# Optimization experiments

Measured on AMD Instinct MI355X. Metric: run time of the kernel, lower is better.

Reference implementation:

```python
"""One inference step of a hybrid diffusion / flow-matching backbone (2 post-norm DeepNorm layers).

Each layer = [parallel-branch token-mixer sub-layer] then [squared-ReLU MLP sub-layer], both adaLN-modulated
(shift, scale, gate from SiLU(cond) through a per-layer linear map) and combined as x <- LayerNorm(alpha*x + gate*f(x')).
The token-mixer sub-layer has ONE combined input projection whose columns are partitioned among four mixers and
four per-channel branch gates:
  A: multi-head latent attention (low-rank q / kv latents, decoupled rotary key), 4 heads
  B: bidirectional multi-scale retention in chunkwise-recurrent form (one scan per direction), 4 heads
  C: windowed GQA (|i-j| <= 128) with per-head sink logit, banded 128-blocks, 4 q / 2 kv heads
  D: GQA with per-head RMS-normalised q/k, 4 q / 2 kv heads, dense, 128-query blocks
Each branch is projected to D_MODEL, merged with sigmoid gates, then one output projection.
Latent tokens use 2-D axial rotary positions (row = t // GRID_W, column = t % GRID_W); context tokens carry no position.

Inputs:
  x_prompt (BATCH, SEQ, D_MODEL)            context tokens of new requests (group i)
  x_sample (DEC_BATCH, DEC_SEQ, D_MODEL)    noisy latent tokens (group ii)
  cache_mla_ckv (DEC_BATCH, DEPTH, PAST_LEN, MLA_KV_RANK)
  cache_mla_kpe (DEC_BATCH, DEPTH, PAST_LEN, MLA_ROPE)
  cache_win_k / cache_win_v (DEC_BATCH, DEPTH, PAST_LEN, WIN_KV_HEADS, HEAD_DIM)
  cache_gqa_k / cache_gqa_v (DEC_BATCH, DEPTH, PAST_LEN, GQA_KV_HEADS, HEAD_DIM)
  state_ret_fwd / state_ret_bwd (DEC_BATCH, DEPTH, RET_HEADS, RET_DK, RET_DV)
  c (DEC_BATCH, D_MODEL) conditioning, c_ctx (D_MODEL,) learned context conditioning, then weights.
Output tuple:
  (y_prompt (BATCH, SEQ, D_MODEL), y_sample (DEC_BATCH, DEC_SEQ, D_MODEL),
   new_mla_ckv (BATCH, DEPTH, SEQ, MLA_KV_RANK), new_mla_kpe (BATCH, DEPTH, SEQ, MLA_ROPE),
   new_win_k, new_win_v (BATCH, DEPTH, SEQ, WIN_KV_HEADS, HEAD_DIM),
   new_gqa_k, new_gqa_v (BATCH, DEPTH, SEQ, GQA_KV_HEADS, HEAD_DIM),
   new_ret_fwd, new_ret_bwd (BATCH, DEPTH, RET_HEADS, RET_DK, RET_DV))
"""
import jax, jax.numpy as jnp
from jax import lax
import numpy as np

D_MODEL = 1024
BATCH = 32
SEQ = 256
DEPTH = 2
DEC_BATCH = 4
DEC_SEQ = 2048
PAST_LEN = 256

GRID_W = 64
BLOCK = 128
WINDOW = 128
ROPE_BASE = 10000.0
NORM_EPS = 1e-6
NEG_INF = -1e30

N_BRANCH = 4
BRANCH_W = D_MODEL // N_BRANCH
HEAD_DIM = 64

MLA_HEADS = BRANCH_W // HEAD_DIM
MLA_NOPE = HEAD_DIM
MLA_ROPE = HEAD_DIM // 2
MLA_V = HEAD_DIM
MLA_Q_RANK = BRANCH_W
MLA_KV_RANK = BRANCH_W // 2
MLA_SCALE = (MLA_NOPE + MLA_ROPE) ** -0.5

RET_HEADS = BRANCH_W // HEAD_DIM
RET_DK = HEAD_DIM
RET_DV = HEAD_DIM

WIN_HEADS = BRANCH_W // HEAD_DIM
WIN_KV_HEADS = WIN_HEADS // 2
WIN_GROUP = WIN_HEADS // WIN_KV_HEADS

GQA_HEADS = BRANCH_W // HEAD_DIM
GQA_KV_HEADS = GQA_HEADS // 2
GQA_GROUP = GQA_HEADS // GQA_KV_HEADS

ATT_SCALE = HEAD_DIM ** -0.5
D_FF = 4 * D_MODEL
ALPHA = (2.0 * DEPTH) ** 0.25
BETA = (8.0 * DEPTH) ** -0.25

IN_SIZES = (MLA_Q_RANK, MLA_KV_RANK, MLA_ROPE,
            RET_HEADS * RET_DK, RET_HEADS * RET_DK, RET_HEADS * RET_DV, RET_HEADS * RET_DV,
            WIN_HEADS * HEAD_DIM, WIN_KV_HEADS * HEAD_DIM, WIN_KV_HEADS * HEAD_DIM,
            GQA_HEADS * HEAD_DIM, GQA_KV_HEADS * HEAD_DIM, GQA_KV_HEADS * HEAD_DIM,
            N_BRANCH * D_MODEL)
IN_DIM = sum(IN_SIZES)


def _rmsnorm(x, g):
    xf = x.astype(jnp.float32)
    y = xf * lax.rsqrt(jnp.mean(xf * xf, -1, keepdims=True) + NORM_EPS)
    return (y * g.astype(jnp.float32)).astype(x.dtype)


def _layernorm(x, g, b):
    xf = x.astype(jnp.float32)
    mu = jnp.mean(xf, -1, keepdims=True)
    var = jnp.mean(jnp.square(xf - mu), -1, keepdims=True)
    y = (xf - mu) * lax.rsqrt(var + NORM_EPS) * g.astype(jnp.float32) + b.astype(jnp.float32)
    return y.astype(x.dtype)


def _axial_rope(t, rot_dim):
    rows = t // GRID_W
    row = jnp.repeat(jnp.arange(rows, dtype=jnp.float32), GRID_W)
    col = (jnp.arange(t) % GRID_W).astype(jnp.float32)
    n_freq = rot_dim // 4
    inv = ROPE_BASE ** (-jnp.arange(n_freq, dtype=jnp.float32) / n_freq)
    ang = jnp.concatenate([row[:, None] * inv, col[:, None] * inv], axis=-1)
    return jnp.cos(ang), jnp.sin(ang)


def _apply_rope(x, cos, sin):
    half = x.shape[-1] // 2
    x1, x2 = x[..., :half], x[..., half:]
    c = cos[None, :, None, :].astype(x.dtype)
    s = sin[None, :, None, :].astype(x.dtype)
    return jnp.concatenate([x1 * c - x2 * s, x1 * s + x2 * c], axis=-1)


def _softmax(s, sink):
    if sink is None:
        return jax.nn.softmax(s, axis=-1)
    sink = sink.astype(jnp.float32)
    m = jnp.maximum(jnp.max(s, -1, keepdims=True), sink)
    e = jnp.exp(s - m)
    return e / (jnp.sum(e, -1, keepdims=True) + jnp.exp(sink - m))


def _dense_attention(q, k, v, sink=None):
    b, t, kh, g, dq = q.shape
    dv = v.shape[-1]
    nb = t // BLOCK
    qb = jnp.moveaxis(q.reshape(b, nb, BLOCK, kh, g, dq), 1, 0)
    sink_b = None if sink is None else sink[None, :, :, None, None]

    def one_block(qblk):
        s = jnp.einsum('bqkgd,bskd->bkgqs', qblk, k).astype(jnp.float32)
        p = _softmax(s, sink_b).astype(v.dtype)
        return jnp.einsum('bkgqs,bskd->bqkgd', p, v)

    o = lax.map(one_block, qb)
    return jnp.moveaxis(o, 0, 1).reshape(b, t, kh, g, dv)


def _banded_attention(q, k, v, k_ctx, v_ctx, sink):
    b, t, kh, g, d = q.shape
    nb = t // BLOCK
    pad = ((0, 0), (BLOCK, BLOCK), (0, 0), (0, 0))

    def band(a):
        ap = jnp.pad(a, pad).reshape(b, nb + 2, BLOCK, kh, a.shape[-1])
        return jnp.concatenate([ap[:, :-2], ap[:, 1:-1], ap[:, 2:]], axis=2)

    kb, vb = band(k), band(v)
    qb = q.reshape(b, nb, BLOCK, kh, g, d)
    qpos = jnp.arange(nb)[:, None] * BLOCK + jnp.arange(BLOCK)[None, :]
    kpos = jnp.arange(nb)[:, None] * BLOCK - BLOCK + jnp.arange(3 * BLOCK)[None, :]
    valid = ((jnp.abs(qpos[:, :, None] - kpos[:, None, :]) <= WINDOW)
             & (kpos[:, None, :] >= 0) & (kpos[:, None, :] < t))
    s_loc = jnp.einsum('bnqkgd,bnskd->bnkgqs', qb, kb).astype(jnp.float32)
    s_loc = jnp.where(valid[None, :, None, None], s_loc, NEG_INF)
    s_ctx = jnp.einsum('bnqkgd,bskd->bnkgqs', qb, k_ctx).astype(jnp.float32)
    p = _softmax(jnp.concatenate([s_loc, s_ctx], -1), sink[None, None, :, :, None, None]).astype(v.dtype)
    nl = 3 * BLOCK
    o = (jnp.einsum('bnkgqs,bnskd->bnqkgd', p[..., :nl], vb)
         + jnp.einsum('bnkgqs,bskd->bnqkgd', p[..., nl:], v_ctx))
    return o.reshape(b, t, kh, g, v.shape[-1])


def _retention_dir(q, k, v, log_gamma, s0, strict):
    b, t, h, dk = q.shape
    dv = v.shape[-1]
    nc = t // BLOCK
    lg = log_gamma.astype(jnp.float32)
    idx = jnp.arange(BLOCK, dtype=jnp.float32)
    diff = idx[:, None] - idx[None, :]
    mask = (diff > 0) if strict else (diff >= 0)
    dmat = jnp.where(mask[None], jnp.exp(jnp.maximum(diff, 0.0)[None] * lg[:, None, None]), 0.0)
    q_dec = jnp.exp((idx[:, None] + 1.0) * lg[None, :])
    k_dec = jnp.exp((BLOCK - 1.0 - idx)[:, None] * lg[None, :])
    c_dec = jnp.exp(BLOCK * lg)

    def chunks(a):
        return jnp.moveaxis(a.astype(jnp.float32).reshape(b, nc, BLOCK, h, a.shape[-1]), 1, 0)

    def step(state, inp):
        qc, kc, vc = inp
        att = jnp.einsum('bihd,bjhd->bhij', qc, kc) * dmat
        intra = jnp.einsum('bhij,bjhe->bihe', att, vc)
        inter = jnp.einsum('bihd,bhde->bihe', qc, state) * q_dec[None, :, :, None]
        state = (state * c_dec[None, :, None, None]
                 + jnp.einsum('bjhd,bjhe->bhde', kc * k_dec[None, :, :, None], vc))
        return state, intra + inter

    s_fin, o = lax.scan(step, s0.astype(jnp.float32), (chunks(q), chunks(k), chunks(v)))
    return jnp.moveaxis(o, 0, 1).reshape(b, t, h, dv), s_fin


def _bi_retention(q, k, v, lg_f, lg_b, s0_f, s0_b):
    o_f, s_f = _retention_dir(q, k, v, lg_f, s0_f, False)
    o_b, s_b = _retention_dir(q[:, ::-1], k[:, ::-1], v[:, ::-1], lg_b, s0_b, True)
    return o_f + o_b[:, ::-1], s_f, s_b


def _retention_out(o, gate, gain):
    mu = jnp.mean(o, -1, keepdims=True)
    var = jnp.mean(jnp.square(o - mu), -1, keepdims=True)
    y = ((o - mu) * lax.rsqrt(var + NORM_EPS)).reshape(o.shape[0], o.shape[1], -1) * gain.astype(jnp.float32)
    return jax.nn.silu(gate) * y.astype(gate.dtype)


def _project(h, lp):
    b, t, _ = h.shape
    split_at = np.cumsum(IN_SIZES)[:-1].tolist()
    (q_lat, kv_lat, k_pe, rq, rk, rv, rg, wq, wk, wv, gq, gk, gv, gates) = jnp.split(h @ lp['w_in'], split_at, axis=-1)
    qa = (_rmsnorm(q_lat, lp['mla_q_norm']) @ lp['mla_w_uq']).reshape(b, t, MLA_HEADS, MLA_NOPE + MLA_ROPE)
    return dict(
        a_q_nope=qa[..., :MLA_NOPE], a_q_pe=qa[..., MLA_NOPE:],
        a_ckv=_rmsnorm(kv_lat, lp['mla_kv_norm']), a_k_pe=k_pe,
        b_q=rq.reshape(b, t, RET_HEADS, RET_DK),
        b_k=rk.reshape(b, t, RET_HEADS, RET_DK) * (RET_DK ** -0.5),
        b_v=rv.reshape(b, t, RET_HEADS, RET_DV), b_g=rg,
        c_q=wq.reshape(b, t, WIN_HEADS, HEAD_DIM),
        c_k=wk.reshape(b, t, WIN_KV_HEADS, HEAD_DIM),
        c_v=wv.reshape(b, t, WIN_KV_HEADS, HEAD_DIM),
        d_q=_rmsnorm(gq.reshape(b, t, GQA_HEADS, HEAD_DIM), lp['gqa_q_norm']),
        d_k=_rmsnorm(gk.reshape(b, t, GQA_KV_HEADS, HEAD_DIM), lp['gqa_k_norm']),
        d_v=gv.reshape(b, t, GQA_KV_HEADS, HEAD_DIM),
        gates=gates)


def _mla_keys(ckv, k_pe, lp):
    b, s, _ = ckv.shape
    k_nope = (ckv @ lp['mla_w_uk']).reshape(b, s, MLA_HEADS, MLA_NOPE)
    v = (ckv @ lp['mla_w_uv']).reshape(b, s, MLA_HEADS, MLA_V)
    k = jnp.concatenate([k_nope, jnp.broadcast_to(k_pe[:, :, None, :], (b, s, MLA_HEADS, MLA_ROPE))], -1)
    return k, v


def _merge(outs, gates, lp):
    terms = [jax.nn.sigmoid(gates[..., i * D_MODEL:(i + 1) * D_MODEL]) * (o @ lp['w_branch'][i])
             for i, o in enumerate(outs)]
    return (terms[0] + terms[1] + terms[2] + terms[3]) @ lp['w_o']


def _context_mixer(h, lp):
    p = _project(h, lp)
    b, t, _ = h.shape
    ka, va = _mla_keys(p['a_ckv'], p['a_k_pe'], lp)
    qa = jnp.concatenate([p['a_q_nope'], p['a_q_pe']], -1) * MLA_SCALE
    o_a = _dense_attention(qa[:, :, :, None, :], ka, va)
    zeros = jnp.zeros((b, RET_HEADS, RET_DK, RET_DV), jnp.float32)
    o_b, s_f, s_b = _bi_retention(p['b_q'], p['b_k'], p['b_v'], jax.nn.log_sigmoid(lp['ret_decay_fwd']),
                                  jax.nn.log_sigmoid(lp['ret_decay_bwd']), zeros, zeros)
    o_b = _retention_out(o_b, p['b_g'], lp['ret_gn_gain'])
    sink = lp['win_sink'].reshape(WIN_KV_HEADS, WIN_GROUP)
    qc = p['c_q'].reshape(b, t, WIN_KV_HEADS, WIN_GROUP, HEAD_DIM) * ATT_SCALE
    o_c = _dense_attention(qc, p['c_k'], p['c_v'], sink)
    qd = p['d_q'].reshape(b, t, GQA_KV_HEADS, GQA_GROUP, HEAD_DIM) * ATT_SCALE
    o_d = _dense_attention(qd, p['d_k'], p['d_v'])
    y = _merge([o_a.reshape(b, t, -1), o_b, o_c.reshape(b, t, -1), o_d.reshape(b, t, -1)], p['gates'], lp)
    ctx_state = (p['a_ckv'], p['a_k_pe'], p['c_k'], p['c_v'], p['d_k'], p['d_v'],
                 s_f.astype(h.dtype), s_b.astype(h.dtype))
    return y, ctx_state


def _latent_mixer(h, lp, ckv_c, kpe_c, kc_c, vc_c, kd_c, vd_c, sf_c, sb_c):
    p = _project(h, lp)
    b, t, _ = h.shape
    cos_a, sin_a = _axial_rope(t, MLA_ROPE)
    cos_h, sin_h = _axial_rope(t, HEAD_DIM)
    q_pe = _apply_rope(p['a_q_pe'], cos_a, sin_a)
    k_pe = _apply_rope(p['a_k_pe'][:, :, None, :], cos_a, sin_a)[:, :, 0]
    ka, va = _mla_keys(jnp.concatenate([p['a_ckv'], ckv_c], 1), jnp.concatenate([k_pe, kpe_c], 1), lp)
    qa = jnp.concatenate([p['a_q_nope'], q_pe], -1) * MLA_SCALE
    o_a = _dense_attention(qa[:, :, :, None, :], ka, va)
    o_b, _, _ = _bi_retention(p['b_q'], p['b_k'], p['b_v'], jax.nn.log_sigmoid(lp['ret_decay_fwd']),
                              jax.nn.log_sigmoid(lp['ret_decay_bwd']), sf_c, sb_c)
    o_b = _retention_out(o_b, p['b_g'], lp['ret_gn_gain'])
    sink = lp['win_sink'].reshape(WIN_KV_HEADS, WIN_GROUP)
    qc = _apply_rope(p['c_q'], cos_h, sin_h).reshape(b, t, WIN_KV_HEADS, WIN_GROUP, HEAD_DIM) * ATT_SCALE
    kc = _apply_rope(p['c_k'], cos_h, sin_h)
    o_c = _banded_attention(qc, kc, p['c_v'], kc_c, vc_c, sink)
    qd = _apply_rope(p['d_q'], cos_h, sin_h).reshape(b, t, GQA_KV_HEADS, GQA_GROUP, HEAD_DIM) * ATT_SCALE
    kd = jnp.concatenate([_apply_rope(p['d_k'], cos_h, sin_h), kd_c], 1)
    vd = jnp.concatenate([p['d_v'], vd_c], 1)
    o_d = _dense_attention(qd, kd, vd)
    return _merge([o_a.reshape(b, t, -1), o_b, o_c.reshape(b, t, -1), o_d.reshape(b, t, -1)], p['gates'], lp)


def _layer(x, cond, lp, mixer_fn):
    mod = jax.nn.silu(cond) @ lp['w_ada'] + lp['b_ada']
    sh1, sc1, g1, sh2, sc2, g2 = jnp.split(mod[:, None, :], 6, axis=-1)
    y, extra = mixer_fn(x * (1 + sc1) + sh1)
    x = _layernorm(ALPHA * x + g1 * y, lp['ln1_g'], lp['ln1_b'])
    h = x * (1 + sc2) + sh2
    f = jnp.square(jax.nn.relu(h @ lp['w_up'])) @ lp['w_down']
    x = _layernorm(ALPHA * x + g2 * f, lp['ln2_g'], lp['ln2_b'])
    return x, extra


def setup_inputs(seed: int = 0) -> dict:
    key = jax.random.key(seed)
    ks = iter(jax.random.split(key, 40))

    def nrm(shape, scale):
        return scale * jax.random.normal(next(ks), shape, jnp.float32)

    base_logit = jnp.log(2.0 ** (5.0 + jnp.arange(RET_HEADS, dtype=jnp.float32)) - 1.0)
    return {
        'x_prompt': nrm((BATCH, SEQ, D_MODEL), 1.0),
        'x_sample': nrm((DEC_BATCH, DEC_SEQ, D_MODEL), 1.0),
        'cache_mla_ckv': nrm((DEC_BATCH, DEPTH, PAST_LEN, MLA_KV_RANK), 1.0),
        'cache_mla_kpe': nrm((DEC_BATCH, DEPTH, PAST_LEN, MLA_ROPE), 1.0),
        'cache_win_k': nrm((DEC_BATCH, DEPTH, PAST_LEN, WIN_KV_HEADS, HEAD_DIM), 1.0),
        'cache_win_v': nrm((DEC_BATCH, DEPTH, PAST_LEN, WIN_KV_HEADS, HEAD_DIM), 1.0),
        'cache_gqa_k': nrm((DEC_BATCH, DEPTH, PAST_LEN, GQA_KV_HEADS, HEAD_DIM), 1.0),
        'cache_gqa_v': nrm((DEC_BATCH, DEPTH, PAST_LEN, GQA_KV_HEADS, HEAD_DIM), 1.0),
        'state_ret_fwd': nrm((DEC_BATCH, DEPTH, RET_HEADS, RET_DK, RET_DV), 0.5),
        'state_ret_bwd': nrm((DEC_BATCH, DEPTH, RET_HEADS, RET_DK, RET_DV), 0.5),
        'c': nrm((DEC_BATCH, D_MODEL), 1.0),
        'c_ctx': nrm((D_MODEL,), 1.0),
        'w_ada': nrm((DEPTH, D_MODEL, 6 * D_MODEL), 0.5 * D_MODEL ** -0.5),
        'b_ada': nrm((DEPTH, 6 * D_MODEL), 0.1),
        'w_in': nrm((DEPTH, D_MODEL, IN_DIM), D_MODEL ** -0.5),
        'mla_q_norm': 1.0 + nrm((DEPTH, MLA_Q_RANK), 0.02),
        'mla_w_uq': nrm((DEPTH, MLA_Q_RANK, MLA_HEADS * (MLA_NOPE + MLA_ROPE)), MLA_Q_RANK ** -0.5),
        'mla_kv_norm': 1.0 + nrm((DEPTH, MLA_KV_RANK), 0.02),
        'mla_w_uk': nrm((DEPTH, MLA_KV_RANK, MLA_HEADS * MLA_NOPE), MLA_KV_RANK ** -0.5),
        'mla_w_uv': nrm((DEPTH, MLA_KV_RANK, MLA_HEADS * MLA_V), MLA_KV_RANK ** -0.5),
        'ret_decay_fwd': base_logit + nrm((DEPTH, RET_HEADS), 0.1),
        'ret_decay_bwd': base_logit + nrm((DEPTH, RET_HEADS), 0.1),
        'ret_gn_gain': 1.0 + nrm((DEPTH, RET_HEADS * RET_DV), 0.02),
        'win_sink': nrm((DEPTH, WIN_HEADS), 0.5),
        'gqa_q_norm': 1.0 + nrm((DEPTH, HEAD_DIM), 0.02),
        'gqa_k_norm': 1.0 + nrm((DEPTH, HEAD_DIM), 0.02),
        'w_branch': nrm((DEPTH, N_BRANCH, BRANCH_W, D_MODEL), BETA * BRANCH_W ** -0.5),
        'w_o': nrm((DEPTH, D_MODEL, D_MODEL), BETA * D_MODEL ** -0.5),
        'ln1_g': 1.0 + nrm((DEPTH, D_MODEL), 0.02),
        'ln1_b': nrm((DEPTH, D_MODEL), 0.02),
        'w_up': nrm((DEPTH, D_MODEL, D_FF), D_MODEL ** -0.5),
        'w_down': nrm((DEPTH, D_FF, D_MODEL), BETA * D_FF ** -0.5),
        'ln2_g': 1.0 + nrm((DEPTH, D_MODEL), 0.02),
        'ln2_b': nrm((DEPTH, D_MODEL), 0.02),
    }


def reference(x_prompt, x_sample, cache_mla_ckv, cache_mla_kpe, cache_win_k, cache_win_v, cache_gqa_k,
              cache_gqa_v, state_ret_fwd, state_ret_bwd, c, c_ctx, w_ada, b_ada, w_in, mla_q_norm, mla_w_uq,
              mla_kv_norm, mla_w_uk, mla_w_uv, ret_decay_fwd, ret_decay_bwd, ret_gn_gain, win_sink, gqa_q_norm,
              gqa_k_norm, w_branch, w_o, ln1_g, ln1_b, w_up, w_down, ln2_g, ln2_b):
    layers = [dict(w_ada=w_ada[l], b_ada=b_ada[l], w_in=w_in[l], mla_q_norm=mla_q_norm[l], mla_w_uq=mla_w_uq[l],
                   mla_kv_norm=mla_kv_norm[l], mla_w_uk=mla_w_uk[l], mla_w_uv=mla_w_uv[l],
                   ret_decay_fwd=ret_decay_fwd[l], ret_decay_bwd=ret_decay_bwd[l], ret_gn_gain=ret_gn_gain[l],
                   win_sink=win_sink[l], gqa_q_norm=gqa_q_norm[l], gqa_k_norm=gqa_k_norm[l],
                   w_branch=w_branch[l], w_o=w_o[l], ln1_g=ln1_g[l], ln1_b=ln1_b[l], w_up=w_up[l],
                   w_down=w_down[l], ln2_g=ln2_g[l], ln2_b=ln2_b[l]) for l in range(DEPTH)]

    xp = x_prompt
    ctx_states = []
    for l in range(DEPTH):
        lp = layers[l]
        xp, st = _layer(xp, c_ctx[None, :], lp, lambda hh, lp=lp: _context_mixer(hh, lp))
        ctx_states.append(st)
    y_prompt = xp
    new_mla_ckv = jnp.stack([s[0] for s in ctx_states], axis=1)
    new_mla_kpe = jnp.stack([s[1] for s in ctx_states], axis=1)
    new_win_k = jnp.stack([s[2] for s in ctx_states], axis=1)
    new_win_v = jnp.stack([s[3] for s in ctx_states], axis=1)
    new_gqa_k = jnp.stack([s[4] for s in ctx_states], axis=1)
    new_gqa_v = jnp.stack([s[5] for s in ctx_states], axis=1)
    new_ret_fwd = jnp.stack([s[6] for s in ctx_states], axis=1)
    new_ret_bwd = jnp.stack([s[7] for s in ctx_states], axis=1)

    xs = x_sample
    for l in range(DEPTH):
        lp = layers[l]

        def mix(hh, lp=lp, l=l):
            return _latent_mixer(hh, lp, cache_mla_ckv[:, l], cache_mla_kpe[:, l], cache_win_k[:, l],
                                 cache_win_v[:, l], cache_gqa_k[:, l], cache_gqa_v[:, l],
                                 state_ret_fwd[:, l], state_ret_bwd[:, l]), None

        xs, _ = _layer(xs, c, lp, mix)
    y_sample = xs

    return (y_prompt, y_sample, new_mla_ckv, new_mla_kpe, new_win_k, new_win_v, new_gqa_k, new_gqa_v,
            new_ret_fwd, new_ret_bwd)
```

## Files before the change

kernel.hip:

```cpp
#define SINGLE_LAUNCH 1
#include <hip/hip_runtime.h>
#include <hip/hip_cooperative_groups.h>
#include <cstdio>
#include <cstdint>
namespace cg = cooperative_groups;

namespace pg8 {
#define PG8_LAS __attribute__((address_space(3)))
typedef unsigned short bf16_t;
typedef short bf16x8 __attribute__((ext_vector_type(8)));
typedef float f32x4 __attribute__((ext_vector_type(4)));
typedef unsigned u32x4 __attribute__((ext_vector_type(4)));
constexpr int BM = 256, BK = 64, HALF = 128, HTB = HALF * BK * 2  , STAGE_BYTES = 8 * HTB, NXCD = 8, WGM = 8;

__host__ __device__ __forceinline__ int lds_byte(int r, int c) { const int st = (r >> 4) * 2 + (c >> 5), rr = r & 15, cc = c & 31, ob = rr * 64 + cc * 2; return st * 1024 + (ob ^ (((ob >> 9) & 1) << 5)); }
__host__ __device__ __forceinline__ void stage_rc(int b, int& R, int& C) { const int st = b / 1024, sb = b % 1024, swz = sb ^ (((sb >> 9) & 1) << 5); R = (st >> 1) * 16 + swz / 64; C = (st & 1) * 32 + (swz % 64) / 2; }
__host__ __device__ __forceinline__ int perm32(int rho) { const int n = rho >> 4, i = rho & 15; return 8 * (i >> 2) + 4 * n + (i & 3); }


struct Unit { int pm, pn; };
struct Gemm { const bf16_t* A; const bf16_t* Bt; int M, N, K; int lda; int agt; size_t ago; };
__device__ __forceinline__ const char* uni_ptr(const char* p) { const unsigned long long v = (unsigned long long)p; const unsigned lo = __builtin_amdgcn_readfirstlane((unsigned)v), hi = __builtin_amdgcn_readfirstlane((unsigned)(v >> 32)); return (const char*)(((unsigned long long)hi << 32) | lo); }

struct StaticOrder {
    int nM, nN, nwg, G, c;
    __host__ __device__ void init(int M, int N, int G_, int c_) { nM = M / BM; nN = N / BM; nwg = nM * nN; G = G_; c = c_; }
    __host__ __device__ bool next(int i, Unit& u) const {
        const long L = (long)i * G + c; if (L >= nwg) return false;
        int wgid = (int)L; { const int q = nwg / NXCD, r = nwg % NXCD, xcd = wgid % NXCD, off = wgid / NXCD; wgid = (xcd < r ? xcd * (q + 1) : r * (q + 1) + (xcd - r) * q) + off; }
        const int nig = WGM * nN, gid = wgid / nig, fm = gid * WGM, gsz = (nM - fm) < WGM ? (nM - fm) : WGM;
        u.pm = fm + ((wgid % nig) % gsz); u.pn = (wgid % nig) / gsz; return true;
    }
    __device__ __forceinline__ void a_ready(const Unit&) const {}
    __device__ __forceinline__ void done(const Unit&) const {}
};
__device__ __forceinline__ unsigned cvt_pk_bf16(float lo, float hi) { unsigned r; asm volatile("v_cvt_pk_bf16_f32 %0, %1, %2" : "=v"(r) : "v"(lo), "v"(hi)); return r; }
template <class Epi, class Sched, bool ALIGN_EPI = false, bool SP2 = false>
__device__ __forceinline__ void gemm_phase(PG8_LAS unsigned char* lds, const Gemm g, const Sched& S, const Epi& E) {
    int tid_l = threadIdx.x; asm volatile("" : "+v"(tid_l)); const int tid = tid_l, wid = __builtin_amdgcn_readfirstlane(tid >> 6), lane = tid & 63, wr = wid >> 2, wc = wid & 3, fr = lane & 15, fq = lane >> 4;
    const int K = g.K, nt = K / BK;
    unsigned voffA[2], voffB[2];
#pragma unroll
    for (int i = 0; i < 2; ++i) { int R, C; stage_rc(tid * 16 + i * 8192, R, C); const int Rb = Epi::PERM ? ((R & ~31) + perm32(R & 31)) : R;
        voffA[i] = (unsigned)(R * g.lda + C) * 2u; voffB[i] = (unsigned)(Rb * K + C) * 2u; }
    const size_t kstep = (size_t)(BK * 2);
    const size_t hstepB = (size_t)HALF * K * 2, hstepA = (size_t)HALF * g.lda * 2;
    const size_t tstepB = 2 * hstepB, tstepA = 2 * hstepA;
    const unsigned ldsw = (unsigned)wid * 1024u;
    const int aoff = lds_byte(wr * 64 + fr, fq * 8), boff = lds_byte(wc * 32 + fr, fq * 8);
#define PG8_SA(b, h) (((b) * 2 + (h)) * HTB)
#define PG8_SB(b, h) ((4 + (b) * 2 + (h)) * HTB)
#define PG8_STAGE(bufoff, gbase, voff) do { _Pragma("unroll") for (int _i = 0; _i < 2; ++_i) \
        __builtin_amdgcn_global_load_lds((const unsigned*)(uni_ptr((const char*)(gbase)) + (voff)[_i]), (PG8_LAS unsigned*)(lds + (bufoff) + ldsw + _i * 8192), 16, 0, 0); } while (0)
#define PG8_LDA(dst, b, h) do { _Pragma("unroll") for (int m = 0; m < 4; ++m) _Pragma("unroll") for (int k = 0; k < 2; ++k) dst[m][k] = *(const PG8_LAS bf16x8*)(lds + PG8_SA(b, h) + aoff + m * 2048 + k * 1024); } while (0)
#define PG8_LDB(dst, b, h) do { _Pragma("unroll") for (int n = 0; n < 2; ++n) _Pragma("unroll") for (int k = 0; k < 2; ++k) dst[n][k] = *(const PG8_LAS bf16x8*)(lds + PG8_SB(b, h) + boff + n * 2048 + k * 1024); } while (0)
#define PG8_MMA(ai, bj, At, Bt) do { __builtin_amdgcn_s_setprio(1); _Pragma("unroll") for (int m = 0; m < 4; ++m) _Pragma("unroll") for (int n = 0; n < 2; ++n) _Pragma("unroll") for (int k = 0; k < 2; ++k) \
        acc[ai][bj][m][n] = __builtin_amdgcn_mfma_f32_16x16x32_bf16(Bt[n][k], At[m][k], acc[ai][bj][m][n], 0, 0, 0); __builtin_amdgcn_s_setprio(0); } while (0)
#define PG8_WAIT_V(n) asm volatile("s_waitcnt vmcnt(" #n ")" ::: "memory")
#define PG8_WAIT_L(n) asm volatile("s_waitcnt lgkmcnt(" #n ")" ::: "memory")
#define PG8_BAR __builtin_amdgcn_s_barrier()
#define PG8_SCHED __builtin_amdgcn_sched_barrier(0)
    Unit cur, nxt; int ui = 0;
    if (!S.next(0, cur)) return;
    f32x4 acc[2][2][4][2];
#pragma unroll
    for (int a = 0; a < 2; ++a)
#pragma unroll
        for (int b = 0; b < 2; ++b)
#pragma unroll
            for (int m = 0; m < 4; ++m)
#pragma unroll
                for (int n = 0; n < 2; ++n) acc[a][b][m][n] = (f32x4){0.f, 0.f, 0.f, 0.f};
    bf16x8 At[4][2], B0[2][2], B1[2][2];
    const char* cA = (const char*)g.A + (size_t)cur.pm * tstepA + (size_t)(cur.pn / g.agt) * g.ago; const char* cB = (const char*)g.Bt + (size_t)cur.pn * tstepB;
    S.a_ready(cur);
    if constexpr (SP2) {
        PG8_STAGE(PG8_SB(0, 0), cB, voffB); PG8_STAGE(PG8_SB(0, 1), cB + hstepB, voffB); PG8_STAGE(PG8_SA(0, 0), cA, voffA); PG8_STAGE(PG8_SA(0, 1), cA + hstepA, voffA);
        if (wr == 1) PG8_BAR;
        PG8_WAIT_V(2); PG8_BAR;
        PG8_STAGE(PG8_SB(1, 0), cB + kstep, voffB); PG8_STAGE(PG8_SA(1, 0), cA + kstep, voffA); PG8_STAGE(PG8_SB(1, 1), cB + hstepB + kstep, voffB);
        PG8_WAIT_V(6); PG8_BAR;
    } else {
        PG8_STAGE(PG8_SB(0, 0), cB, voffB); PG8_STAGE(PG8_SA(0, 0), cA, voffA); PG8_STAGE(PG8_SB(0, 1), cB + hstepB, voffB); PG8_STAGE(PG8_SA(0, 1), cA + hstepA, voffA);
        if (wr == 1) PG8_BAR;
        PG8_WAIT_V(4); PG8_BAR;
        PG8_STAGE(PG8_SB(1, 0), cB + kstep, voffB); PG8_STAGE(PG8_SA(1, 0), cA + kstep, voffA); PG8_STAGE(PG8_SB(1, 1), cB + hstepB + kstep, voffB);
        PG8_WAIT_V(6); PG8_BAR;
    }
    for (;;) {
        const bool has_next = S.next(ui + 1, nxt);
        const char* nA = has_next ? (const char*)g.A + (size_t)nxt.pm * tstepA + (size_t)(nxt.pn / g.agt) * g.ago : cA; const char* nB = has_next ? (const char*)g.Bt + (size_t)nxt.pn * tstepB : cB;
        for (int t = 0; t < nt; t += 2) {
            const bool last = (t == nt - 2);
            const char* a1 = cA + (size_t)(t + 1) * kstep;
            const char* a2 = last ? nA : cA + (size_t)(t + 2) * kstep; const char* b2 = last ? nB : cB + (size_t)(t + 2) * kstep;
            const char* a3 = a2 + kstep; const char* b3 = b2 + kstep;
            if (last && has_next) S.a_ready(nxt);
            if constexpr (SP2) {
            PG8_LDB(B0, 0, 0); PG8_LDB(B1, 0, 1); PG8_SCHED; PG8_LDA(At, 0, 0); PG8_STAGE(PG8_SA(1, 1), a1 + hstepA, voffA);
            PG8_WAIT_V(8); PG8_WAIT_L(0); PG8_BAR; PG8_MMA(0, 0, At, B0); PG8_MMA(0, 1, At, B1); PG8_BAR; PG8_SCHED;
            PG8_LDA(At, 0, 1); PG8_STAGE(PG8_SB(0, 0), b2, voffB); PG8_STAGE(PG8_SB(0, 1), b2 + hstepB, voffB); PG8_STAGE(PG8_SA(0, 0), a2, voffA);
            PG8_WAIT_V(8); PG8_WAIT_L(0); PG8_BAR; PG8_MMA(1, 0, At, B0); PG8_MMA(1, 1, At, B1); PG8_BAR; PG8_SCHED;
            PG8_LDB(B0, 1, 0); PG8_LDB(B1, 1, 1); PG8_SCHED; PG8_LDA(At, 1, 0); PG8_STAGE(PG8_SA(0, 1), a2 + hstepA, voffA);
            PG8_WAIT_V(8); PG8_WAIT_L(0); PG8_BAR; PG8_MMA(0, 0, At, B0); PG8_MMA(0, 1, At, B1); PG8_BAR; PG8_SCHED;
            PG8_LDA(At, 1, 1); PG8_STAGE(PG8_SB(1, 0), b3, voffB); PG8_STAGE(PG8_SB(1, 1), b3 + hstepB, voffB); PG8_STAGE(PG8_SA(1, 0), a3, voffA);
            PG8_WAIT_V(8); PG8_WAIT_L(0); PG8_BAR; PG8_MMA(1, 0, At, B0); PG8_MMA(1, 1, At, B1); PG8_BAR; PG8_SCHED;
            } else {
            PG8_LDB(B0, 0, 0); PG8_SCHED; PG8_LDA(At, 0, 0); PG8_STAGE(PG8_SA(1, 1), a1 + hstepA, voffA);
            PG8_WAIT_L(8); PG8_BAR; PG8_WAIT_L(0); PG8_MMA(0, 0, At, B0); PG8_BAR; PG8_SCHED;
            PG8_LDB(B1, 0, 1); PG8_STAGE(PG8_SB(0, 0), b2, voffB);
            PG8_BAR; PG8_WAIT_L(0); PG8_MMA(0, 1, At, B1); PG8_BAR;
            PG8_LDA(At, 0, 1); PG8_STAGE(PG8_SA(0, 0), a2, voffA);
            PG8_BAR; PG8_WAIT_L(0); PG8_MMA(1, 0, At, B0); PG8_BAR; PG8_SCHED;
            PG8_STAGE(PG8_SB(0, 1), b2 + hstepB, voffB);
            PG8_WAIT_V(6); PG8_BAR; PG8_MMA(1, 1, At, B1); PG8_BAR;
            PG8_LDB(B0, 1, 0); PG8_SCHED; PG8_LDA(At, 1, 0); PG8_STAGE(PG8_SA(0, 1), a2 + hstepA, voffA);
            PG8_WAIT_L(8); PG8_BAR; PG8_WAIT_L(0); PG8_MMA(0, 0, At, B0); PG8_BAR; PG8_SCHED;
            PG8_LDB(B1, 1, 1); PG8_STAGE(PG8_SB(1, 0), b3, voffB);
            PG8_BAR; PG8_WAIT_L(0); PG8_MMA(0, 1, At, B1); PG8_BAR;
            PG8_LDA(At, 1, 1); PG8_STAGE(PG8_SA(1, 0), a3, voffA);
            PG8_BAR; PG8_WAIT_L(0); PG8_MMA(1, 0, At, B0); PG8_BAR; PG8_SCHED;
            PG8_STAGE(PG8_SB(1, 1), b3 + hstepB, voffB);
            PG8_WAIT_V(6); PG8_BAR; PG8_MMA(1, 1, At, B1); PG8_BAR;
            }
        }
        if constexpr (ALIGN_EPI) { if (wr == 0) PG8_BAR; }
        if constexpr (!Epi::AFTER_DRAIN) { E(acc, cur, wr, wc, fr, fq); S.done(cur); }
        if (!has_next) break;
#pragma unroll
        for (int a = 0; a < 2; ++a)
#pragma unroll
            for (int b = 0; b < 2; ++b)
#pragma unroll
                for (int m = 0; m < 4; ++m)
#pragma unroll
                    for (int n = 0; n < 2; ++n) acc[a][b][m][n] = (f32x4){0.f, 0.f, 0.f, 0.f};
        cur = nxt; cA = nA; cB = nB; ++ui;
        if constexpr (ALIGN_EPI) { if (wr == 1) PG8_BAR; }
    }
    PG8_WAIT_V(0);
    if constexpr (!ALIGN_EPI) { if (wr == 0) PG8_BAR; }
    PG8_BAR;
    if constexpr (Epi::AFTER_DRAIN) { E.fused(acc, cur, wr, wc, fr, fq, lds, wid, lane); S.done(cur); }
#undef PG8_SA
#undef PG8_SB
#undef PG8_STAGE
#undef PG8_LDA
#undef PG8_LDB
#undef PG8_MMA
#undef PG8_WAIT_V
#undef PG8_WAIT_L
#undef PG8_BAR
#undef PG8_SCHED
}
}

#define LAS __attribute__((address_space(3)))
typedef unsigned short bf16;
typedef short bf16x8 __attribute__((ext_vector_type(8)));
typedef float f32x4 __attribute__((ext_vector_type(4)));
typedef unsigned u32x4 __attribute__((ext_vector_type(4)));
typedef unsigned u32x2 __attribute__((ext_vector_type(2)));

constexpr int NTHR = 512, NWAVES = 8, GRID = 256;
constexpr int M = 16384, MCTX = 8192, D = 1024, FF = 4096;
constexpr int IN_DIM = 6560, NPROJ = 2560, NGATE = 4096, NIN = NPROJ + NGATE;
constexpr int MKV = 17408;
constexpr int MKVP = 18432;
constexpr float EPS = 1e-6f, ALPHA = 1.4142135623730951f, MLA_SCALE = 0.10206207261596575f * 1.4426950408889634f  , LOG2_BASE = 13.287712379549449f;
constexpr int LDS_BYTES = 147456;

#ifndef REPMASK
#define REPMASK 0
#endif
#define NREP(kind) (((REPMASK >> (kind)) & 1) ? 2 : 1)
constexpr size_t MiB = 1u << 20;
constexpr size_t WS_MOD = 0;
constexpr size_t WS_SSQ = 256 * 1024, WS_SSKV = 512 * 1024;
constexpr size_t WS_CTR = 768 * 1024;
constexpr size_t WS_XBAR = 832 * 1024;
constexpr size_t WS_CACHE = 1 * MiB, CACHE_L = 1280 * 1024;
constexpr size_t CA_KPE = 0, CA_WK = 64 * 1024, CA_WV = 320 * 1024, CA_GK = 576 * 1024, CA_GV = 832 * 1024;
constexpr size_t WS_WIN = 4 * MiB, WS_WUQ = 17 * MiB, WS_WUKV = 17 * MiB + 256 * 1024, WS_WB = 18 * MiB, WS_WO4 = 20 * MiB, WS_WUP = 28 * MiB, WS_WDN = 36 * MiB;
constexpr size_t WS_B = 44 * MiB;
constexpr size_t WS_C = 108 * MiB;
constexpr size_t C_QL = 0, C_RQ = 8 * MiB, C_RK = 16 * MiB, C_RV = 24 * MiB, C_RG = 32 * MiB, C_WQ = 40 * MiB, C_WKV = 48 * MiB, C_GQ = 56 * MiB, C_GKV = 64 * MiB;
constexpr size_t C_CKV = 72 * MiB, C_KPE = 77 * MiB, C_QA = 78 * MiB, C_KN = 90 * MiB, C_VA = 99 * MiB;
constexpr size_t C_RVT = C_RV, C_MVT = C_VA, C_RKT = 108 * MiB, C_WVT = 116 * MiB, C_GVT = 120 * MiB;
static_assert(C_VA + (size_t)MKVP * 256 * 2 <= 128 * MiB && C_KN + (size_t)MKVP * 256 * 2 <= C_VA && C_CKV + (size_t)MKVP * 128 * 2 <= C_KPE, "region C");
constexpr size_t O_Y = 0, O_CKV = 16777216, O_KPE = 18874368, O_WK = 19398656, O_WV = 21495808, O_GK = 23592960, O_GV = 25690112, O_RF = 27787264, O_RB = 28835840;

struct Args { const float* in[34]; float* out; unsigned char* ws; int ph_lo, ph_hi; };
typedef const __attribute__((address_space(4))) Args& KARGS;
__device__ __forceinline__ const __attribute__((address_space(4))) Args* ka_fresh() { const __attribute__((address_space(4))) Args* p = (const __attribute__((address_space(4))) Args*)__builtin_amdgcn_kernarg_segment_ptr(); asm volatile("" : "+s"(p)); return p; }

__device__ __forceinline__ unsigned pk2(float lo, float hi) { unsigned r; asm("v_cvt_pk_bf16_f32 %0, %1, %2" : "=v"(r) : "v"(lo), "v"(hi)); return r; }
__device__ __forceinline__ unsigned f2bf(float f) { return pk2(f, 0.f) & 0xffffu; }
__device__ __forceinline__ float bflo(unsigned u) { return __builtin_bit_cast(float, u << 16); }
__device__ __forceinline__ float bfhi(unsigned u) { return __builtin_bit_cast(float, u & 0xffff0000u); }
__device__ __forceinline__ u32x4 pk8(const f32x4& a, const f32x4& b) { u32x4 w; w.x = pk2(a[0], a[1]); w.y = pk2(a[2], a[3]); w.z = pk2(b[0], b[1]); w.w = pk2(b[2], b[3]); return w; }
__device__ __forceinline__ void st_t8(bf16* T, size_t ld, int col0, int row, const f32x4& v0, const f32x4& v1) {
    bf16* p = T + (size_t)col0 * ld + row;
    const unsigned w0 = pk2(v0[0], v0[1]), w1 = pk2(v0[2], v0[3]), w2 = pk2(v1[0], v1[1]), w3 = pk2(v1[2], v1[3]);
    p[0] = (bf16)w0; p[ld] = (bf16)(w0 >> 16); p[2 * ld] = (bf16)w1; p[3 * ld] = (bf16)(w1 >> 16);
    p[4 * ld] = (bf16)w2; p[5 * ld] = (bf16)(w2 >> 16); p[6 * ld] = (bf16)w3; p[7 * ld] = (bf16)(w3 >> 16);
}
__device__ __forceinline__ float sigmoidf_(float x) { return 1.f / (1.f + __expf(-x)); }
__device__ __forceinline__ float sin_turns(float t) { return __builtin_amdgcn_sinf(t); }
__device__ __forceinline__ float cos_turns(float t) { return __builtin_amdgcn_cosf(t); }
__device__ __forceinline__ float rope_turns(float p, int j, float inv_nf) { const float a = p * __builtin_amdgcn_exp2f(-(float)j * inv_nf * LOG2_BASE) * 0.15915494309189535f; return a - floorf(a); }


struct EpiBase { static constexpr bool PERM = true, AFTER_DRAIN = false; };

struct EpiProj : EpiBase {
    unsigned char* ws; float* out; int l;
    const float *gq_lat, *gkv_lat, *gqn, *gkn;
    __device__ __forceinline__ void operator()(const f32x4 (&acc)[2][2][4][2], const pg8::Unit& u, int wr, int wc, int fr_, int fq_) const {
        int fr = fr_, fq = fq_; asm volatile("" : "+v"(fr), "+v"(fq));
        unsigned char* C = ws + WS_C;
        const int pn = u.pn;
        const bool isctx = u.pm < (MCTX / 256);
#pragma unroll
        for (int ai = 0; ai < 2; ++ai)
#pragma unroll
            for (int m = 0; m < 4; ++m) {
                const int row = u.pm * 256 + ai * 128 + wr * 64 + m * 16 + fr;
                f32x4 a0 = acc[ai][0][m][0], a1 = acc[ai][0][m][1], b0 = acc[ai][1][m][0], b1 = acc[ai][1][m][1];
                const int c0 = wc * 32 + fq * 8;
                const int tl = isctx ? (row & 255) : ((row - MCTX) & 2047);
                const size_t crow = isctx ? ((size_t)((row >> 8) * 2 + l) * 256 + tl) : 0;
                const float prow = (float)(tl >> 6), pcol = (float)(tl & 63);
                if (pn == 0) {
                    float ss = 0.f;
#pragma unroll
                    for (int e = 0; e < 4; ++e) ss += a0[e] * a0[e] + a1[e] * a1[e] + b0[e] * b0[e] + b1[e] * b1[e];
                    ss += __shfl_xor(ss, 16); ss += __shfl_xor(ss, 32);
                    if (fq == 0) ((float*)(ws + WS_SSQ))[row * 4 + wc] = ss;
                    const f32x4 g0 = *(const f32x4*)(gq_lat + c0), g1 = *(const f32x4*)(gq_lat + c0 + 4), g2 = *(const f32x4*)(gq_lat + 128 + c0), g3 = *(const f32x4*)(gq_lat + 128 + c0 + 4);
                    bf16* dst = (bf16*)(C + C_QL) + (size_t)row * 256;
                    *(u32x4*)(dst + c0) = pk8(a0 * g0, a1 * g1); *(u32x4*)(dst + 128 + c0) = pk8(b0 * g2, b1 * g3);
                } else if (pn == 1) {
                    float ss = 0.f;
#pragma unroll
                    for (int e = 0; e < 4; ++e) ss += a0[e] * a0[e] + a1[e] * a1[e];
                    ss += __shfl_xor(ss, 16); ss += __shfl_xor(ss, 32);
                    if (fq == 0) ((float*)(ws + WS_SSKV))[row * 4 + wc] = ss;
                    const f32x4 g0 = *(const f32x4*)(gkv_lat + c0), g1 = *(const f32x4*)(gkv_lat + c0 + 4);
                    a0 = a0 * g0; a1 = a1 * g1;
                    *(u32x4*)((bf16*)(C + C_CKV) + (size_t)row * 128 + c0) = pk8(a0, a1);
                    if (isctx) { float* o = out + O_CKV + crow * 128 + c0; *(f32x4*)o = a0; *(f32x4*)(o + 4) = a1; }
                    if (wc == 0) {
                        if (isctx) { float* o = out + O_KPE + crow * 32; *(f32x4*)(o + 4 * fq) = b0; *(f32x4*)(o + 16 + 4 * fq) = b1; }
                        else {
                            const float p = fq < 2 ? prow : pcol;
#pragma unroll
                            for (int e = 0; e < 4; ++e) { const float t = rope_turns(p, (4 * fq + e) & 7, 0.125f), cs = cos_turns(t), sn = sin_turns(t); const float x1 = b0[e], x2 = b1[e]; b0[e] = x1 * cs - x2 * sn; b1[e] = x1 * sn + x2 * cs; }
                        }
                        bf16* dst = (bf16*)(C + C_KPE) + (size_t)row * 32;
                        u32x2 w0, w1; w0.x = pk2(b0[0], b0[1]); w0.y = pk2(b0[2], b0[3]); w1.x = pk2(b1[0], b1[1]); w1.y = pk2(b1[2], b1[3]);
                        *(u32x2*)(dst + 4 * fq) = w0; *(u32x2*)(dst + 16 + 4 * fq) = w1;
                    }
                } else if (pn <= 5) {
                    if (pn == 3) { a0 = a0 * 0.125f; a1 = a1 * 0.125f; b0 = b0 * 0.125f; b1 = b1 * 0.125f; }
                    if (pn == 5) {
#pragma unroll
                        for (int e = 0; e < 4; ++e) { a0[e] *= sigmoidf_(a0[e]); a1[e] *= sigmoidf_(a1[e]); b0[e] *= sigmoidf_(b0[e]); b1[e] *= sigmoidf_(b1[e]); }
                    }
                    if (pn != 4) { bf16* dst = (bf16*)(C + C_RQ + (size_t)(pn - 2) * 8 * MiB) + (size_t)row * 256; *(u32x4*)(dst + c0) = pk8(a0, a1); *(u32x4*)(dst + 128 + c0) = pk8(b0, b1); }
                    if (pn == 3 || pn == 4) { bf16* T = (bf16*)(C + (pn == 3 ? C_RKT : C_RVT)); st_t8(T, M, c0, row, a0, a1); st_t8(T, M, 128 + c0, row, b0, b1); }
                } else {
                    const bool qtile = (pn == 6 || pn == 8), normt = (pn >= 8);
                    const bool isv = (!qtile && wc >= 2);
                    if (normt && !isv) {
                        float ss = 0.f;
#pragma unroll
                        for (int e = 0; e < 4; ++e) ss += a0[e] * a0[e] + a1[e] * a1[e] + b0[e] * b0[e] + b1[e] * b1[e];
                        ss += __shfl_xor(ss, 16); ss += __shfl_xor(ss, 32);
                        const float rs = 1.f / sqrtf(ss * (1.f / 64.f) + EPS);
                        const float* gn = qtile ? gqn : gkn;
                        const f32x4 g0 = *(const f32x4*)(gn + 8 * fq), g1 = *(const f32x4*)(gn + 8 * fq + 4), g2 = *(const f32x4*)(gn + 32 + 8 * fq), g3 = *(const f32x4*)(gn + 36 + 8 * fq);
                        a0 = a0 * g0 * rs; a1 = a1 * g1 * rs; b0 = b0 * g2 * rs; b1 = b1 * g3 * rs;
                    }
                    if (isctx && !qtile) {
                        const size_t ob = (pn == 7) ? (isv ? O_WV : O_WK) : (isv ? O_GV : O_GK);
                        float* o = out + ob + crow * 128 + (wc & 1) * 64 + 8 * fq;
                        *(f32x4*)o = a0; *(f32x4*)(o + 4) = a1; *(f32x4*)(o + 32) = b0; *(f32x4*)(o + 36) = b1;
                    }
                    if (!isctx && !isv) {
                        const float p = fq < 2 ? prow : pcol;
#pragma unroll
                        for (int e = 0; e < 4; ++e) {
                            const float t = rope_turns(p, (8 * fq + e) & 15, 0.0625f), cs = cos_turns(t), sn = sin_turns(t);
                            const float x1 = a0[e], x2 = b0[e]; a0[e] = x1 * cs - x2 * sn; b0[e] = x1 * sn + x2 * cs;
                            const float t2 = rope_turns(p, (8 * fq + 4 + e) & 15, 0.0625f), cs2 = cos_turns(t2), sn2 = sin_turns(t2);
                            const float y1 = a1[e], y2 = b1[e]; a1[e] = y1 * cs2 - y2 * sn2; b1[e] = y1 * sn2 + y2 * cs2;
                        }
                    }
                    if (qtile) { constexpr float QS = 0.125f * 1.4426950408889634f; a0 = a0 * QS; a1 = a1 * QS; b0 = b0 * QS; b1 = b1 * QS; }
                    size_t boff; int coff;
                    if (pn == 6) { boff = C_WQ; coff = wc * 64; } else if (pn == 8) { boff = C_GQ; coff = wc * 64; }
                    else { boff = (pn == 7) ? C_WKV : C_GKV; coff = (isv ? 128 : 0) + (wc & 1) * 64; }
                    if (isv) { bf16* T = (bf16*)(C + (pn == 7 ? C_WVT : C_GVT)); st_t8(T, M, (wc & 1) * 64 + 8 * fq, row, a0, a1); st_t8(T, M, (wc & 1) * 64 + 32 + 8 * fq, row, b0, b1); }
                    else { bf16* dst = (bf16*)(C + boff) + (size_t)row * 256 + coff + 8 * fq; *(u32x4*)dst = pk8(a0, a1); *(u32x4*)(dst + 32) = pk8(b0, b1); }
                }
                asm volatile("" ::: "memory"); __builtin_amdgcn_sched_barrier(0);
            }
    }
};

struct EpiQa : EpiBase {
    unsigned char* ws;
    __device__ __forceinline__ void operator()(const f32x4 (&acc)[2][2][4][2], const pg8::Unit& u, int wr, int wc, int fr_, int fq_) const {
        int fr = fr_, fq = fq_; asm volatile("" : "+v"(fr), "+v"(fq));
        bf16* QA = (bf16*)(ws + WS_C + C_QA);
        const float* ssq = (const float*)(ws + WS_SSQ);
        const bool isctx = u.pm < (MCTX / 256);
#pragma unroll
        for (int ai = 0; ai < 2; ++ai)
#pragma unroll
            for (int m = 0; m < 4; ++m) {
                const int row = u.pm * 256 + ai * 128 + wr * 64 + m * 16 + fr;
                const f32x4 s4 = *(const f32x4*)(ssq + row * 4);
                const float rs = MLA_SCALE / sqrtf(((s4[0] + s4[1]) + (s4[2] + s4[3])) * (1.f / 256.f) + EPS);
                f32x4 a0 = acc[ai][0][m][0] * rs, a1 = acc[ai][0][m][1] * rs, b0 = acc[ai][1][m][0] * rs, b1 = acc[ai][1][m][1] * rs;
                bf16* dst = QA + (size_t)row * 384;
                if (u.pn == 0) {
                    const int p0 = wc * 32 + fq * 8, p1 = 128 + p0;
                    *(u32x4*)(dst + (p0 >> 6) * 96 + (p0 & 63)) = pk8(a0, a1);
                    *(u32x4*)(dst + (p1 >> 6) * 96 + (p1 & 63)) = pk8(b0, b1);
                } else {
                    if (!isctx) {
                        const int tl = (row - MCTX) & 2047; const float p = fq < 2 ? (float)(tl >> 6) : (float)(tl & 63);
#pragma unroll
                        for (int e = 0; e < 4; ++e) { const float t = rope_turns(p, (4 * fq + e) & 7, 0.125f), cs = cos_turns(t), sn = sin_turns(t); const float x1 = a0[e], x2 = a1[e]; a0[e] = x1 * cs - x2 * sn; a1[e] = x1 * sn + x2 * cs; }
                    }
                    u32x2 w0, w1; w0.x = pk2(a0[0], a0[1]); w0.y = pk2(a0[2], a0[3]); w1.x = pk2(a1[0], a1[1]); w1.y = pk2(a1[2], a1[3]);
                    *(u32x2*)(dst + wc * 96 + 64 + 4 * fq) = w0; *(u32x2*)(dst + wc * 96 + 80 + 4 * fq) = w1;
                }
                asm volatile("" ::: "memory"); __builtin_amdgcn_sched_barrier(0);
            }
    }
};

struct EpiKv : EpiBase {
    unsigned char* ws;
    __device__ __forceinline__ void operator()(const f32x4 (&acc)[2][2][4][2], const pg8::Unit& u, int wr, int wc, int fr_, int fq_) const {
        int fr = fr_, fq = fq_; asm volatile("" : "+v"(fr), "+v"(fq));
        bf16* O = (bf16*)(ws + WS_C + (u.pn == 0 ? C_KN : C_VA));
        const float* sskv = (const float*)(ws + WS_SSKV);
        const bool tok = u.pm < (M / 256);
#pragma unroll
        for (int ai = 0; ai < 2; ++ai)
#pragma unroll
            for (int m = 0; m < 4; ++m) {
                const int row = u.pm * 256 + ai * 128 + wr * 64 + m * 16 + fr;
                float rs = 1.f;
                if (tok) { const f32x4 s4 = *(const f32x4*)(sskv + row * 4); rs = 1.f / sqrtf(((s4[0] + s4[1]) + (s4[2] + s4[3])) * (1.f / 128.f) + EPS); }
                if (u.pn == 0) { bf16* dst = O + (size_t)row * 256 + wc * 32 + fq * 8;
                    *(u32x4*)dst = pk8(acc[ai][0][m][0] * rs, acc[ai][0][m][1] * rs); *(u32x4*)(dst + 128) = pk8(acc[ai][1][m][0] * rs, acc[ai][1][m][1] * rs); }
                else { st_t8(O, MKVP, wc * 32 + fq * 8, row, acc[ai][0][m][0] * rs, acc[ai][0][m][1] * rs); st_t8(O, MKVP, 128 + wc * 32 + fq * 8, row, acc[ai][1][m][0] * rs, acc[ai][1][m][1] * rs); }
                asm volatile("" ::: "memory"); __builtin_amdgcn_sched_barrier(0);
            }
    }
};

template <int ACT> struct EpiAct : EpiBase {
    bf16* O; int ldc;
    __device__ __forceinline__ void operator()(const f32x4 (&acc)[2][2][4][2], const pg8::Unit& u, int wr, int wc, int fr_, int fq_) const {
        int fr = fr_, fq = fq_; asm volatile("" : "+v"(fr), "+v"(fq));
#pragma unroll
        for (int ai = 0; ai < 2; ++ai)
#pragma unroll
            for (int m = 0; m < 4; ++m) {
                const int row = u.pm * 256 + ai * 128 + wr * 64 + m * 16 + fr;
                bf16* dst = O + (size_t)row * ldc + u.pn * 256 + wc * 32 + fq * 8;
#pragma unroll
                for (int bj = 0; bj < 2; ++bj) {
                    f32x4 v0 = acc[ai][bj][m][0], v1 = acc[ai][bj][m][1];
#pragma unroll
                    for (int e = 0; e < 4; ++e) {
                        if (ACT == 0) { v0[e] = sigmoidf_(v0[e]); v1[e] = sigmoidf_(v1[e]); }
                        else { const float r0 = fmaxf(v0[e], 0.f), r1 = fmaxf(v1[e], 0.f); v0[e] = r0 * r0; v1[e] = r1 * r1; }
                    }
                    *(u32x4*)(dst + bj * 128) = pk8(v0, v1);
                }
                asm volatile("" ::: "memory"); __builtin_amdgcn_sched_barrier(0);
            }
    }
};

struct BranchOrder {
    int c;
    __device__ __forceinline__ bool next(int i, pg8::Unit& u) const { if (i >= 4) return false; u.pm = c >> 2; u.pn = i * 4 + (c & 3); return true; }
    __device__ __forceinline__ void a_ready(const pg8::Unit&) const {}
    __device__ __forceinline__ void done(const pg8::Unit&) const {}
};
struct EpiMerge : EpiBase {
    const bf16* GT; bf16* MG;
    __device__ __forceinline__ void operator()(const f32x4 (&acc)[2][2][4][2], const pg8::Unit& u, int wr, int wc, int fr_, int fq_) const {
        int fr = fr_, fq = fq_; asm volatile("" : "+v"(fr), "+v"(fq));
        const int br = u.pn >> 2, ct = u.pn & 3;
#pragma unroll
        for (int ai = 0; ai < 2; ++ai)
#pragma unroll
            for (int m = 0; m < 4; ++m) {
                const int row = u.pm * 256 + ai * 128 + wr * 64 + m * 16 + fr;
                const bf16* gp = GT + (size_t)row * 4096 + u.pn * 256 + wc * 32 + fq * 8;
                bf16* mp = MG + (size_t)row * 2048 + ct * 256 + wc * 32 + fq * 8;
#pragma unroll
                for (int bj = 0; bj < 2; ++bj) {
                    const u32x4 g = *(const u32x4*)(gp + bj * 128);
                    const f32x4 v0 = acc[ai][bj][m][0], v1 = acc[ai][bj][m][1];
                    float r0 = bflo(g.x) * v0[0], r1 = bfhi(g.x) * v0[1], r2 = bflo(g.y) * v0[2], r3 = bfhi(g.y) * v0[3], r4 = bflo(g.z) * v1[0], r5 = bfhi(g.z) * v1[1], r6 = bflo(g.w) * v1[2], r7 = bfhi(g.w) * v1[3];
                    if (br > 0) { const u32x4 p = *(const u32x4*)(mp + bj * 128); r0 += bflo(p.x); r1 += bfhi(p.x); r2 += bflo(p.y); r3 += bfhi(p.y); r4 += bflo(p.z); r5 += bfhi(p.z); r6 += bflo(p.w); r7 += bfhi(p.w); }
                    u32x4 w; w.x = pk2(r0, r1); w.y = pk2(r2, r3); w.z = pk2(r4, r5); w.w = pk2(r6, r7);
                    *(u32x4*)(mp + bj * 128) = w;
                }
                asm volatile("" ::: "memory"); __builtin_amdgcn_sched_barrier(0);
            }
    }
};

struct EpiRes : EpiBase {
    const float* xp; const float* xs;
    const float* gate;
    float* Z;
    __device__ __forceinline__ void operator()(const f32x4 (&acc)[2][2][4][2], const pg8::Unit& u, int wr, int wc, int fr_, int fq_) const {
        int fr = fr_, fq = fq_; asm volatile("" : "+v"(fr), "+v"(fq));
        const bool isctx = u.pm < (MCTX / 256);
        const int mr = isctx ? 0 : 1 + ((u.pm * 256 - MCTX) >> 11);
        const float* g = gate + (size_t)mr * 6144 + u.pn * 256 + wc * 32 + fq * 8;
        f32x4 gv[2][2];
#pragma unroll
        for (int bj = 0; bj < 2; ++bj) { gv[bj][0] = *(const f32x4*)(g + bj * 128); gv[bj][1] = *(const f32x4*)(g + bj * 128 + 4); }
#pragma unroll
        for (int ai = 0; ai < 2; ++ai)
#pragma unroll
            for (int m = 0; m < 4; ++m) {
                const int row = u.pm * 256 + ai * 128 + wr * 64 + m * 16 + fr;
                const float* x = (isctx ? xp + (size_t)row * 1024 : xs + (size_t)(row - MCTX) * 1024) + u.pn * 256 + wc * 32 + fq * 8;
                float* z = Z + (size_t)row * 1024 + u.pn * 256 + wc * 32 + fq * 8;
#pragma unroll
                for (int bj = 0; bj < 2; ++bj) {
                    const f32x4 x0 = *(const f32x4*)(x + bj * 128), x1 = *(const f32x4*)(x + bj * 128 + 4);
                    *(f32x4*)(z + bj * 128) = x0 * ALPHA + gv[bj][0] * acc[ai][bj][m][0];
                    *(f32x4*)(z + bj * 128 + 4) = x1 * ALPHA + gv[bj][1] * acc[ai][bj][m][1];
                }
                asm volatile("" ::: "memory"); __builtin_amdgcn_sched_barrier(0);
            }
    }
};

__device__ __forceinline__ float wave_sum(float v) {
#pragma unroll
    for (int o = 1; o < 64; o <<= 1) v += __shfl_xor(v, o);
    return v;
}

__device__ __forceinline__ int win_dst_row(int c) {
    if (c < 384) return c;
    if (c < 416) { const int j = c - 384; return 384 + ((j < 16) ? (8 * (j >> 2) + (j & 3)) : (8 * ((j - 16) >> 2) + 4 + (j & 3))); }
    if (c < 1440) return 512 + (c - 416);
    if (c < 2464) {
        int base, slot, i;
        if (c < 1696) { base = 1536; slot = (c - 1440) >> 6; i = (c - 1440) & 63; }
        else if (c < 1824) { base = 1792; slot = (c - 1696) >> 6; i = (c - 1696) & 63; }
        else if (c < 1952) { base = 1792; slot = 2 + ((c - 1824) >> 6); i = (c - 1824) & 63; }
        else if (c < 2208) { base = 2048; slot = (c - 1952) >> 6; i = (c - 1952) & 63; }
        else if (c < 2336) { base = 2304; slot = (c - 2208) >> 6; i = (c - 2208) & 63; }
        else { base = 2304; slot = 2 + ((c - 2336) >> 6); i = (c - 2336) & 63; }
        return base + 128 * (i >> 5) + 32 * slot + (i & 31);
    }
    return 2560 + (c - 2464);
}
__device__ __forceinline__ int wuq_dst_row(int c) {
    const int h = c / 96, i = c - h * 96;
    if (i < 64) return h * 64 + i;
    const int j = i - 64;
    return 256 + 32 * h + ((j < 16) ? (8 * (j >> 2) + (j & 3)) : (8 * ((j - 16) >> 2) + 4 + (j & 3)));
}

template <int MAP> __device__ __forceinline__ void tr_item(const float* W, int N, bf16* WT, int Kd, int row_off, int item, float* scr, int lane, int rep, int repstride) {
    const int nblk = N / 32, kb = item / nblk, nb = item % nblk, k0 = 64 * kb, n0 = 32 * nb;
#pragma unroll 8
    for (int i = 0; i < 32; ++i) { const int kk = 2 * i + (lane >> 5); scr[kk * 33 + (lane & 31)] = W[(size_t)(k0 + kk) * N + n0 + (lane & 31)]; }
    asm volatile("s_waitcnt lgkmcnt(0)" ::: "memory");
    const int c = lane & 7;
#pragma unroll
    for (int j = 0; j < 4; ++j) {
        const int n = (lane >> 3) + 8 * j; const float* s = scr + (8 * c) * 33 + n;
        u32x4 o; o.x = pk2(s[0 * 33], s[1 * 33]); o.y = pk2(s[2 * 33], s[3 * 33]); o.z = pk2(s[4 * 33], s[5 * 33]); o.w = pk2(s[6 * 33], s[7 * 33]);
        const int sc = n0 + n; const int dr = (MAP == 1) ? win_dst_row(sc) : (MAP == 2) ? wuq_dst_row(sc) : sc;
        bf16* d = WT + (size_t)(row_off + dr) * Kd + k0 + 8 * c;
        for (int r = 0; r < rep; ++r) *(u32x4*)(d + r * repstride) = o;
    }
    asm volatile("s_waitcnt lgkmcnt(0)" ::: "memory");
}

__device__ __forceinline__ void conv_weights(KARGS A, int l, unsigned char* lds, int gw, int NGW, int wave, int lane) {
    float* scr = (float*)(lds + 32768 + wave * 8704);
    unsigned char* ws = A.ws;
    constexpr int I_IN = 16 * 205, I_UQ = 4 * 12, I_UK = 2 * 8, I_B = 4 * 32, I_O = 16 * 32, I_UP = 16 * 128, I_DN = 64 * 32;
    constexpr int NIT = I_IN + I_UQ + 2 * I_UK + 4 * I_B + I_O + I_UP + I_DN;
    for (int it = gw; it < NIT; it += NGW) {
        int r = it;
        if (r < I_IN) { tr_item<1>(A.in[14] + (size_t)l * 1024 * IN_DIM, IN_DIM, (bf16*)(ws + WS_WIN), 1024, 0, r, scr, lane, 1, 0); continue; } r -= I_IN;
        if (r < I_UQ) { tr_item<2>(A.in[16] + (size_t)l * 256 * 384, 384, (bf16*)(ws + WS_WUQ), 256, 0, r, scr, lane, 1, 0); continue; } r -= I_UQ;
        if (r < I_UK) { tr_item<0>(A.in[18] + (size_t)l * 128 * 256, 256, (bf16*)(ws + WS_WUKV), 128, 0, r, scr, lane, 1, 0); continue; } r -= I_UK;
        if (r < I_UK) { tr_item<0>(A.in[19] + (size_t)l * 128 * 256, 256, (bf16*)(ws + WS_WUKV), 128, 256, r, scr, lane, 1, 0); continue; } r -= I_UK;
        if (r < 4 * I_B) { const int i = r / I_B; tr_item<0>(A.in[26] + (size_t)(l * 4 + i) * 256 * 1024, 1024, (bf16*)(ws + WS_WB), 256, i * 1024, r % I_B, scr, lane, 1, 0); continue; } r -= 4 * I_B;
        if (r < I_O) { tr_item<0>(A.in[27] + (size_t)l * 1024 * 1024, 1024, (bf16*)(ws + WS_WO4), 1024, 0, r, scr, lane, 1, 0); continue; } r -= I_O;
        if (r < I_UP) { tr_item<0>(A.in[30] + (size_t)l * 1024 * 4096, 4096, (bf16*)(ws + WS_WUP), 1024, 0, r, scr, lane, 1, 0); continue; } r -= I_UP;
        tr_item<0>(A.in[31] + (size_t)l * 4096 * 1024, 1024, (bf16*)(ws + WS_WDN), 4096, 0, r, scr, lane, 1, 0);
    }
}

__device__ __forceinline__ void ph0(KARGS A, unsigned char* lds) {
    int tid_l = threadIdx.x; asm volatile("" : "+v"(tid_l)); const int tid = tid_l, lane = tid & 63, wave = tid >> 6;
    const int G = GRID, gw = blockIdx.x * NWAVES + wave, NGW = G * NWAVES;
    float* mod = (float*)(A.ws + WS_MOD);
    float* sl = (float*)lds; float* red = (float*)(lds + 20480);
    for (int i = tid; i < 5 * 1024; i += NTHR) { const int r = i >> 10, k = i & 1023; const float v = (r == 0) ? A.in[11][k] : A.in[10][(r - 1) * 1024 + k]; sl[i] = v / (1.f + __expf(-v)); }
    __syncthreads();
    for (int item = blockIdx.x; item < 192; item += G) {
        const int l = item / 96, cgp = item % 96, col = cgp * 64 + lane;
        const float* W = A.in[12] + ((size_t)l * 1024 + 128 * wave) * 6144 + col;
        float a0 = 0.f, a1 = 0.f, a2 = 0.f, a3 = 0.f, a4 = 0.f;
#pragma unroll 8
        for (int kk = 0; kk < 128; ++kk) { const float w = W[(size_t)kk * 6144]; const int k = 128 * wave + kk; a0 += sl[k] * w; a1 += sl[1024 + k] * w; a2 += sl[2048 + k] * w; a3 += sl[3072 + k] * w; a4 += sl[4096 + k] * w; }
        red[(wave * 5 + 0) * 64 + lane] = a0; red[(wave * 5 + 1) * 64 + lane] = a1; red[(wave * 5 + 2) * 64 + lane] = a2; red[(wave * 5 + 3) * 64 + lane] = a3; red[(wave * 5 + 4) * 64 + lane] = a4;
        __syncthreads();
        if (tid < 320) { const int r = tid >> 6; float s = 0.f;
#pragma unroll
            for (int w = 0; w < 8; ++w) s += red[(w * 5 + r) * 64 + lane];
            mod[((size_t)l * 5 + r) * 6144 + cgp * 64 + lane] = s + A.in[13][l * 6144 + cgp * 64 + lane]; }
        __syncthreads();
    }
    conv_weights(A, 0, lds, gw, NGW, wave, lane);
    const int gt = blockIdx.x * NTHR + tid, NGT = G * NTHR;
    for (int l = 0; l < 2; ++l) {
        unsigned char* cb = A.ws + WS_CACHE + (size_t)l * CACHE_L;
        for (int i = gt; i < 1024 * 32; i += NGT) { const int r = i >> 5, c = i & 31, b = r >> 8, s = r & 255; ((bf16*)(cb + CA_KPE))[i] = (bf16)f2bf(A.in[3][((size_t)(b * 2 + l) * 256 + s) * 32 + c]); }
        for (int i = gt; i < 1024 * 128; i += NGT) { const int r = i >> 7, c = i & 127, b = r >> 8, s = r & 255; const size_t si = ((size_t)(b * 2 + l) * 256 + s) * 128 + c;
            ((bf16*)(cb + CA_WK))[i] = (bf16)f2bf(A.in[4][si]); ((bf16*)(cb + CA_GK))[i] = (bf16)f2bf(A.in[6][si]);
            ((bf16*)(cb + CA_WV))[c * 1024 + r] = (bf16)f2bf(A.in[5][si]); ((bf16*)(cb + CA_GV))[c * 1024 + r] = (bf16)f2bf(A.in[7][si]); }
    }
    if (blockIdx.x == 0 && tid < 64) ((unsigned*)(A.ws + WS_CTR))[tid] = 0u;
}

template <int MODE> __device__ __forceinline__ void rowpass(KARGS A, int l, bool do_mod, int modl, int mod_sh_off, const float* zsrc) {
    int tid_l = threadIdx.x; asm volatile("" : "+v"(tid_l)); const int tid = tid_l, lane = tid & 63, wave = tid >> 6;
    const int gw = blockIdx.x * NWAVES + wave, NGW = GRID * NWAVES;
    const float* mod = (const float*)(A.ws + WS_MOD);
    const float* lg = (MODE == 1) ? A.in[28] + l * 1024 : A.in[32] + l * 1024;
    const float* lb = (MODE == 1) ? A.in[29] + l * 1024 : A.in[33] + l * 1024;
    for (int m = gw; m < M; m += NGW) {
        const float* src = (MODE == 0) ? ((m < MCTX) ? A.in[0] + (size_t)m * 1024 : A.in[1] + (size_t)(m - MCTX) * 1024) : zsrc + (size_t)m * 1024;
        f32x4 v[4];
#pragma unroll
        for (int j = 0; j < 4; ++j) v[j] = *((const f32x4*)src + lane + 64 * j);
        if (MODE != 0) {
            float s = 0.f;
#pragma unroll
            for (int j = 0; j < 4; ++j) s += (v[j][0] + v[j][1]) + (v[j][2] + v[j][3]);
            const float mean = wave_sum(s) * (1.f / 1024.f); float s2 = 0.f;
#pragma unroll
            for (int j = 0; j < 4; ++j) { v[j] = v[j] - mean; s2 += (v[j][0] * v[j][0] + v[j][1] * v[j][1]) + (v[j][2] * v[j][2] + v[j][3] * v[j][3]); }
            const float rstd = 1.f / sqrtf(wave_sum(s2) * (1.f / 1024.f) + EPS);
            float* yo = A.out + O_Y + (size_t)m * 1024;
#pragma unroll
            for (int j = 0; j < 4; ++j) { const f32x4 g = *((const f32x4*)lg + lane + 64 * j), b = *((const f32x4*)lb + lane + 64 * j); v[j] = v[j] * rstd * g + b; *((f32x4*)yo + lane + 64 * j) = v[j]; }
        }
        if (do_mod) {
            const int mr = (m < MCTX) ? 0 : 1 + ((m - MCTX) >> 11);
            const float* sh = mod + ((size_t)modl * 5 + mr) * 6144 + mod_sh_off; const float* sc = sh + 1024;
            bf16* ho = (bf16*)(A.ws + WS_B + (size_t)m * 4096);
#pragma unroll
            for (int j = 0; j < 4; ++j) { const f32x4 a = *((const f32x4*)sh + lane + 64 * j), c = *((const f32x4*)sc + lane + 64 * j); const f32x4 h = v[j] * (c + 1.f) + a;
                u32x2 w; w.x = pk2(h[0], h[1]); w.y = pk2(h[2], h[3]); *((u32x2*)ho + lane + 64 * j) = w; }
        }
    }
}

struct ASeg { const bf16* k1; const bf16* k2; const bf16* v; int k1s, k2s, vs, nt; };
#define MFMA16(a, b, c) __builtin_amdgcn_mfma_f32_16x16x32_bf16((a), (b), (c), 0, 0, 0)

template <int DQ> __device__ __forceinline__ void attn_unit(unsigned char* lds, const bf16* q, int qs, const ASeg s0, const ASeg s1, const int band, int qpos0, int kpos0, float m0, float l0, bf16* o, int os) {
    constexpr int KSTR = DQ + 8, NKS = DQ / 32, VSTR = 72;
    int tid_l = threadIdx.x; asm volatile("" : "+v"(tid_l)); const int tid = tid_l, lane = tid & 63, w = __builtin_amdgcn_readfirstlane(tid >> 6), i = lane & 15, fq = lane >> 4;
    bf16* Kl = (bf16*)lds; bf16* Vl = (bf16*)(lds + 16384);
    bf16x8 qf[NKS];
#pragma unroll
    for (int ks = 0; ks < NKS; ++ks) qf[ks] = *(const bf16x8*)(q + (size_t)(16 * w + i) * qs + 32 * ks + 8 * fq);
    f32x4 oacc[4];
#pragma unroll
    for (int t = 0; t < 4; ++t) oacc[t] = (f32x4){0.f, 0.f, 0.f, 0.f};
    float mrun = m0, lrun = (fq == 0) ? l0 : 0.f;
    const int ntot = s0.nt + s1.nt;
    const int skey = tid >> 3, sc8 = tid & 7, skey2 = tid >> 2, sc4 = tid & 3;
    u32x4 ak1, ak2 = (u32x4){0u, 0u, 0u, 0u}, av, bk1 = ak2, bk2 = ak2, bv = ak2;
#define ATT_LOAD(K1, K2, V, TT_) do { const bool in0_ = (TT_) < s0.nt; const ASeg& sg_ = in0_ ? s0 : s1; const int tl_ = in0_ ? (TT_) : ((TT_) - s0.nt); \
        K1 = *(const u32x4*)(sg_.k1 + (size_t)(tl_ * 64 + skey) * sg_.k1s + 8 * sc8); V = *(const u32x4*)(sg_.v + (size_t)skey * sg_.vs + tl_ * 64 + 8 * sc8); \
        if (DQ == 96 && tid < 256) K2 = *(const u32x4*)(sg_.k2 + (size_t)(tl_ * 64 + skey2) * sg_.k2s + 8 * sc4); } while (0)
#define ATT_STORE(K1, K2, V) do { *(u32x4*)(Kl + skey * KSTR + 8 * sc8) = K1; if (DQ == 96 && tid < 256) *(u32x4*)(Kl + skey2 * KSTR + 64 + 8 * sc4) = K2; *(u32x4*)(Vl + skey * VSTR + 8 * sc8) = V; } while (0)
#define ATT_COMPUTE(TT_) do { \
         \
        f32x4 s[4]; \
_Pragma("unroll") \
        for (int jt = 0; jt < 4; ++jt) { \
            s[jt] = (f32x4){0.f, 0.f, 0.f, 0.f}; \
_Pragma("unroll") \
            for (int ks = 0; ks < NKS; ++ks) { const bf16x8 kf = *(const bf16x8*)(Kl + (16 * jt + i) * KSTR + 32 * ks + 8 * fq); s[jt] = MFMA16(kf, qf[ks], s[jt]); } \
        } \
        if (band && (TT_) < s0.nt) { \
            const int kb = kpos0 + 64 * (TT_) + 4 * fq; \
_Pragma("unroll") \
            for (int jt = 0; jt < 4; ++jt) \
_Pragma("unroll") \
                for (int r = 0; r < 4; ++r) { const int dd = qpos - (kb + 16 * jt + r); if (dd > 128 || dd < -128) s[jt][r] = -1e30f; } \
        } \
        float mx = -1e30f; \
_Pragma("unroll") \
        for (int jt = 0; jt < 4; ++jt) mx = fmaxf(mx, fmaxf(fmaxf(s[jt][0], s[jt][1]), fmaxf(s[jt][2], s[jt][3]))); \
        mx = fmaxf(mx, __shfl_xor(mx, 16)); mx = fmaxf(mx, __shfl_xor(mx, 32)); \
        const float mnew = fmaxf(mrun, mx), alpha = __builtin_amdgcn_exp2f(mrun - mnew); \
        mrun = mnew; \
        float ps = 0.f; \
        if (band) { \
_Pragma("unroll") \
            for (int jt = 0; jt < 4; ++jt) \
_Pragma("unroll") \
                for (int r = 0; r < 4; ++r) { const float p = (s[jt][r] < -1e29f) ? 0.f : __builtin_amdgcn_exp2f(s[jt][r] - mnew); s[jt][r] = p; ps += p; } \
        } else { \
_Pragma("unroll") \
            for (int jt = 0; jt < 4; ++jt) \
_Pragma("unroll") \
                for (int r = 0; r < 4; ++r) { const float p = __builtin_amdgcn_exp2f(s[jt][r] - mnew); s[jt][r] = p; ps += p; } \
        } \
        lrun = lrun * alpha + ps; \
_Pragma("unroll") \
        for (int t = 0; t < 4; ++t) oacc[t] = oacc[t] * alpha; \
_Pragma("unroll") \
        for (int k2 = 0; k2 < 2; ++k2) { \
            u32x4 pw; pw.x = pk2(s[2 * k2][0], s[2 * k2][1]); pw.y = pk2(s[2 * k2][2], s[2 * k2][3]); pw.z = pk2(s[2 * k2 + 1][0], s[2 * k2 + 1][1]); pw.w = pk2(s[2 * k2 + 1][2], s[2 * k2 + 1][3]); \
            const bf16x8 pb = __builtin_bit_cast(bf16x8, pw); \
_Pragma("unroll") \
            for (int t = 0; t < 4; ++t) { \
                const bf16* vp = Vl + (16 * t + i) * VSTR + 32 * k2 + 4 * fq; \
                const u32x2 va = *(const u32x2*)vp, vb = *(const u32x2*)(vp + 16); \
                u32x4 vw; vw.x = va.x; vw.y = va.y; vw.z = vb.x; vw.w = vb.y; \
                oacc[t] = MFMA16(__builtin_bit_cast(bf16x8, vw), pb, oacc[t]); \
            } \
        } \
 \
} while (0)
    const int qpos = qpos0 + 16 * w + i;
    ATT_LOAD(ak1, ak2, av, 0);
    if (ntot > 1) ATT_LOAD(bk1, bk2, bv, 1);
    for (int tt = 0; tt < ntot; tt += 2) {
        __syncthreads();
        ATT_STORE(ak1, ak2, av);
        __syncthreads();
        if (tt + 2 < ntot) ATT_LOAD(ak1, ak2, av, tt + 2);
        ATT_COMPUTE(tt);
        if (tt + 1 < ntot) {
            __syncthreads();
            ATT_STORE(bk1, bk2, bv);
            __syncthreads();
            if (tt + 3 < ntot) ATT_LOAD(bk1, bk2, bv, tt + 3);
            ATT_COMPUTE(tt + 1);
        }
    }
#undef ATT_LOAD
#undef ATT_STORE
#undef ATT_COMPUTE
    lrun += __shfl_xor(lrun, 16); lrun += __shfl_xor(lrun, 32);
    const float inv = 1.f / lrun;
    bf16* od = o + (size_t)(16 * w + i) * os + 4 * fq;
#pragma unroll
    for (int t = 0; t < 4; ++t) { u32x2 wv; wv.x = pk2(oacc[t][0] * inv, oacc[t][1] * inv); wv.y = pk2(oacc[t][2] * inv, oacc[t][3] * inv); *(u32x2*)(od + 16 * t) = wv; }
}

__device__ __forceinline__ void ret_unit(KARGS A, unsigned char* lds, int l, bool isctx, int b, int h) {
    constexpr int KS = 72, TS = 136;
    int tid_l = threadIdx.x; asm volatile("" : "+v"(tid_l)); const int tid = tid_l, lane = tid & 63, w = __builtin_amdgcn_readfirstlane(tid >> 6), i = lane & 15, fq = lane >> 4;
    bf16* Kl = (bf16*)lds; bf16* Ktl = (bf16*)(lds + 18432); bf16* Vtl = (bf16*)(lds + 35840); bf16* Stl = (bf16*)(lds + 53248);
    unsigned char* C = A.ws + WS_C;
    const int T = isctx ? 256 : 2048, nc = T / 128, base = isctx ? b * 256 : MCTX + b * 2048;
    const bf16* RQ = (const bf16*)(C + C_RQ) + h * 64; const bf16* RK = (const bf16*)(C + C_RK) + h * 64; const bf16* RKT = (const bf16*)(C + C_RKT) + (size_t)(h * 64) * M; const bf16* RVT = (const bf16*)(C + C_RVT) + (size_t)(h * 64) * M; const bf16* RG = (const bf16*)(C + C_RG) + h * 64;
    bf16* OB = (bf16*)(A.ws + WS_B) + 1024 + 256 + h * 64;
    const float* gain = A.in[22] + l * 256 + h * 64;
    const int dt0 = (2 * w) >> 2, et0 = (2 * w) & 3, et1 = et0 + 1;
    for (int dir = 0; dir < 2; ++dir) {
        const float xdec = A.in[dir == 0 ? 20 : 21][l * 4 + h];
        const float l2g = -log1pf(__expf(-xdec)) * 1.4426950408889634f;
        f32x4 st[2];
        if (isctx) { st[0] = (f32x4){0.f, 0.f, 0.f, 0.f}; st[1] = st[0]; }
        else {
            const float* s0 = A.in[dir == 0 ? 8 : 9] + ((size_t)(b * 2 + l) * 4 + h) * 4096;
#pragma unroll
            for (int r = 0; r < 4; ++r) { st[0][r] = s0[(16 * dt0 + 4 * fq + r) * 64 + 16 * et0 + i]; st[1][r] = s0[(16 * dt0 + 4 * fq + r) * 64 + 16 * et1 + i]; }
        }
        __syncthreads();
        { u32x2 w0, w1; w0.x = pk2(st[0][0], st[0][1]); w0.y = pk2(st[0][2], st[0][3]); w1.x = pk2(st[1][0], st[1][1]); w1.y = pk2(st[1][2], st[1][3]);
          *(u32x2*)(Stl + (16 * et0 + i) * KS + 16 * dt0 + 4 * fq) = w0; *(u32x2*)(Stl + (16 * et1 + i) * KS + 16 * dt0 + 4 * fq) = w1; }
        const float cdec = __builtin_amdgcn_exp2f(128.f * l2g);
        for (int c = 0; c < nc; ++c) {
            const int ca = (dir == 0) ? c : nc - 1 - c; const int r0 = base + 128 * ca;
#pragma unroll
            for (int rep = 0; rep < 2; ++rep) {
                const int idx = tid + NTHR * rep, tok = idx >> 3, c8 = idx & 7, rowd = idx >> 4, c16 = idx & 15;
                *(u32x4*)(Kl + tok * KS + 8 * c8) = *(const u32x4*)(RK + (size_t)(r0 + tok) * 256 + 8 * c8);
                *(u32x4*)(Ktl + rowd * TS + 8 * c16) = *(const u32x4*)(RKT + (size_t)rowd * M + r0 + 8 * c16);
                *(u32x4*)(Vtl + rowd * TS + 8 * c16) = *(const u32x4*)(RVT + (size_t)rowd * M + r0 + 8 * c16);
            }
            bf16x8 qf[2];
#pragma unroll
            for (int ks = 0; ks < 2; ++ks) qf[ks] = *(const bf16x8*)(RQ + (size_t)(r0 + 16 * w + i) * 256 + 32 * ks + 8 * fq);
            __syncthreads();
            f32x4 oacc[4];
#pragma unroll
            for (int t = 0; t < 4; ++t) oacc[t] = (f32x4){0.f, 0.f, 0.f, 0.f};
            const int ia = 16 * w + i;
#pragma unroll
            for (int k2 = 0; k2 < 4; ++k2) {
                const bool need = (dir == 0) ? (2 * k2 <= w) : (2 * k2 + 1 >= w);
                if (need) {
                    f32x4 s[2];
#pragma unroll
                    for (int j2 = 0; j2 < 2; ++j2) {
                        const int jt = 2 * k2 + j2;
                        s[j2] = (f32x4){0.f, 0.f, 0.f, 0.f};
#pragma unroll
                        for (int ks = 0; ks < 2; ++ks) { const bf16x8 kf = *(const bf16x8*)(Kl + (16 * jt + i) * KS + 32 * ks + 8 * fq); s[j2] = MFMA16(kf, qf[ks], s[j2]); }
#pragma unroll
                        for (int r = 0; r < 4; ++r) {
                            const int ja = 16 * jt + 4 * fq + r; const int df = (dir == 0) ? (ia - ja) : (ja - ia);
                            const bool ok = (dir == 0) ? (df >= 0) : (df > 0);
                            s[j2][r] = ok ? s[j2][r] * __builtin_amdgcn_exp2f(l2g * (float)df) : 0.f;
                        }
                    }
                    u32x4 pw; pw.x = pk2(s[0][0], s[0][1]); pw.y = pk2(s[0][2], s[0][3]); pw.z = pk2(s[1][0], s[1][1]); pw.w = pk2(s[1][2], s[1][3]);
                    const bf16x8 pb = __builtin_bit_cast(bf16x8, pw);
#pragma unroll
                    for (int t = 0; t < 4; ++t) {
                        const bf16* vp = Vtl + (16 * t + i) * TS + 32 * k2 + 4 * fq;
                        const u32x2 va = *(const u32x2*)vp, vb = *(const u32x2*)(vp + 16);
                        u32x4 vw; vw.x = va.x; vw.y = va.y; vw.z = vb.x; vw.w = vb.y;
                        oacc[t] = MFMA16(__builtin_bit_cast(bf16x8, vw), pb, oacc[t]);
                    }
                }
            }
            {
                const float qd = __builtin_amdgcn_exp2f(l2g * (float)((dir == 0) ? (ia + 1) : (128 - ia)));
#pragma unroll
                for (int t = 0; t < 4; ++t) {
                    f32x4 oi = (f32x4){0.f, 0.f, 0.f, 0.f};
#pragma unroll
                    for (int ks = 0; ks < 2; ++ks) { const bf16x8 sf = *(const bf16x8*)(Stl + (16 * t + i) * KS + 32 * ks + 8 * fq); oi = MFMA16(sf, qf[ks], oi); }
                    oacc[t] = oacc[t] + oi * qd;
                }
            }
            {
                bf16* od = OB + (size_t)(r0 + ia) * 2048 + 4 * fq;
                if (dir == 0) {
#pragma unroll
                    for (int t = 0; t < 4; ++t) { u32x2 wv; wv.x = pk2(oacc[t][0], oacc[t][1]); wv.y = pk2(oacc[t][2], oacc[t][3]); *(u32x2*)(od + 16 * t) = wv; }
                } else {
                    float sm = 0.f;
#pragma unroll
                    for (int t = 0; t < 4; ++t) { const u32x2 pf = *(const u32x2*)(od + 16 * t); oacc[t][0] += bflo(pf.x); oacc[t][1] += bfhi(pf.x); oacc[t][2] += bflo(pf.y); oacc[t][3] += bfhi(pf.y);
                        sm += (oacc[t][0] + oacc[t][1]) + (oacc[t][2] + oacc[t][3]); }
                    sm += __shfl_xor(sm, 16); sm += __shfl_xor(sm, 32);
                    const float mu = sm * (1.f / 64.f); float sq = 0.f;
#pragma unroll
                    for (int t = 0; t < 4; ++t) { oacc[t] = oacc[t] - mu; sq += (oacc[t][0] * oacc[t][0] + oacc[t][1] * oacc[t][1]) + (oacc[t][2] * oacc[t][2] + oacc[t][3] * oacc[t][3]); }
                    sq += __shfl_xor(sq, 16); sq += __shfl_xor(sq, 32);
                    const float rstd = 1.f / sqrtf(sq * (1.f / 64.f) + EPS);
                    const bf16* gp = RG + (size_t)(r0 + ia) * 256 + 4 * fq;
#pragma unroll
                    for (int t = 0; t < 4; ++t) { const u32x2 gg = *(const u32x2*)(gp + 16 * t); const f32x4 gn = *(const f32x4*)(gain + 16 * t + 4 * fq);
                        u32x2 wv; wv.x = pk2(bflo(gg.x) * oacc[t][0] * rstd * gn[0], bfhi(gg.x) * oacc[t][1] * rstd * gn[1]); wv.y = pk2(bflo(gg.y) * oacc[t][2] * rstd * gn[2], bfhi(gg.y) * oacc[t][3] * rstd * gn[3]);
                        *(u32x2*)(od + 16 * t) = wv; }
                }
            }
            __syncthreads();
            st[0] = st[0] * cdec; st[1] = st[1] * cdec;
#pragma unroll
            for (int ks = 0; ks < 4; ++ks) {
                const u32x4 kr = *(const u32x4*)(Ktl + (16 * dt0 + i) * TS + 32 * ks + 8 * fq);
                const int j0 = 32 * ks + 8 * fq;
                float dk[8];
#pragma unroll
                for (int e = 0; e < 8; ++e) dk[e] = __builtin_amdgcn_exp2f(l2g * (float)((dir == 0) ? (127 - j0 - e) : (j0 + e)));
                u32x4 kw; kw.x = pk2(bflo(kr.x) * dk[0], bfhi(kr.x) * dk[1]); kw.y = pk2(bflo(kr.y) * dk[2], bfhi(kr.y) * dk[3]); kw.z = pk2(bflo(kr.z) * dk[4], bfhi(kr.z) * dk[5]); kw.w = pk2(bflo(kr.w) * dk[6], bfhi(kr.w) * dk[7]);
                const bf16x8 kf = __builtin_bit_cast(bf16x8, kw);
                st[0] = MFMA16(kf, *(const bf16x8*)(Vtl + (16 * et0 + i) * TS + 32 * ks + 8 * fq), st[0]);
                st[1] = MFMA16(kf, *(const bf16x8*)(Vtl + (16 * et1 + i) * TS + 32 * ks + 8 * fq), st[1]);
            }
#pragma unroll
            for (int j = 0; j < 2; ++j) { u32x2 w0; w0.x = pk2(st[j][0], st[j][1]); w0.y = pk2(st[j][2], st[j][3]); *(u32x2*)(Stl + (16 * (et0 + j) + i) * KS + 16 * dt0 + 4 * fq) = w0; }
            __syncthreads();
        }
        if (isctx) {
            float* so = A.out + (dir == 0 ? O_RF : O_RB) + ((size_t)(b * 2 + l) * 4 + h) * 4096;
#pragma unroll
            for (int r = 0; r < 4; ++r) { so[(16 * dt0 + 4 * fq + r) * 64 + 16 * et0 + i] = st[0][r]; so[(16 * dt0 + 4 * fq + r) * 64 + 16 * et1 + i] = st[1][r]; }
        }
    }
}

constexpr int NU_ATT = 1680;
__device__ __forceinline__ void attn_dispatch(KARGS A, unsigned char* lds, int l, int u) {
    unsigned char* C = A.ws + WS_C; unsigned char* cb = A.ws + WS_CACHE + (size_t)l * CACHE_L;
    bf16* OBASE = (bf16*)(A.ws + WS_B) + 1024;
    if (u < 16 || (u >= 784 && u < 912)) { const bool rc = (u >= 784); const int v = rc ? u - 784 : u; for (int rr = 0; rr < ((REPMASK & 0x10000) && !rc ? 2 : 1); ++rr) ret_unit(A, lds, l, rc, v >> 2, v & 3); return; }
    int type, b, h, n; bool isctx;
    if (u < 784) { const int v = (u - 16) & 255; type = (u < 272) ? 0 : (u < 528) ? 2 : 1; b = v >> 6; h = (v >> 4) & 3; n = v & 15; isctx = false; }
    else { const int v = u - 912; type = v >> 8; b = (v & 255) >> 3; h = (v >> 1) & 3; n = v & 1; isctx = true; }
    const int T = isctx ? 256 : 2048, base = isctx ? b * 256 : MCTX + b * 2048, q0 = base + 128 * n;
    ASeg s0, s1; s1.nt = 0; s1.k1 = nullptr; s1.k2 = nullptr; s1.v = nullptr; s1.k1s = 0; s1.k2s = 0; s1.vs = 0;
    if (type == 0) {
        const bf16* KN = (const bf16*)(C + C_KN) + h * 64; const bf16* MVT = (const bf16*)(C + C_MVT) + (size_t)(h * 64) * MKVP; const bf16* KPE = (const bf16*)(C + C_KPE);
        s0.k1 = KN + (size_t)base * 256; s0.k1s = 256; s0.k2 = KPE + (size_t)base * 32; s0.k2s = 32; s0.v = MVT + base; s0.vs = MKVP; s0.nt = T / 64;
        if (!isctx) { s1.k1 = KN + (size_t)(M + b * 256) * 256; s1.k1s = 256; s1.k2 = (const bf16*)(cb + CA_KPE) + (size_t)(b * 256) * 32; s1.k2s = 32; s1.v = MVT + (M + b * 256); s1.vs = MKVP; s1.nt = 4; }
        attn_unit<96>(lds, (const bf16*)(C + C_QA) + (size_t)q0 * 384 + h * 96, 384, s0, s1, 0, 0, 0, -1e30f, 0.f, OBASE + (size_t)q0 * 2048 + h * 64, 2048);
    } else {
        const int kh = h >> 1; const bool win = (type == 1);
        const bf16* KV = (const bf16*)(C + (win ? C_WKV : C_GKV)) + kh * 64;
        int klo = 0, khi = T;
        if (win && !isctx) { klo = 128 * (n - 1); if (klo < 0) klo = 0; khi = 128 * (n + 2); if (khi > T) khi = T; }
        s0.k1 = KV + (size_t)(base + klo) * 256; s0.k1s = 256; s0.k2 = nullptr; s0.k2s = 0; s0.v = (const bf16*)(C + (win ? C_WVT : C_GVT)) + (size_t)(kh * 64) * M + base + klo; s0.vs = M; s0.nt = (khi - klo) / 64;
        if (!isctx) { s1.k1 = (const bf16*)(cb + (win ? CA_WK : CA_GK)) + (size_t)(b * 256) * 128 + kh * 64; s1.k1s = 128; s1.v = (const bf16*)(cb + (win ? CA_WV : CA_GV)) + (size_t)(kh * 64) * 1024 + b * 256; s1.vs = 1024; s1.nt = 4; }
        float m0 = -1e30f, l0 = 0.f;
        if (win) { m0 = A.in[23][l * 4 + h] * 1.4426950408889634f; l0 = 1.f; }
        attn_unit<64>(lds, (const bf16*)(C + (win ? C_WQ : C_GQ)) + (size_t)q0 * 256 + h * 64, 256, s0, s1, (win && !isctx) ? 1 : 0, 128 * n, klo, m0, l0, OBASE + (size_t)q0 * 2048 + (win ? 512 : 768) + h * 64, 2048);
    }
}

#define XB_TMO      128
#define XB_XCNT(j)  (256  + 64 * (j))
#define XB_XSUB(j)  (1280 + 64 * (j))
#define XB_XGEN(j)  (2304 + 64 * (j))
#define XB_TOP      3328
#define XB_TOPGEN   3392
#define XCD_BAR_WORDS 3456
#define XB_SPIN_CAP (1u << 18)

__device__ __forceinline__ unsigned xb_ld(unsigned* p)              { return __hip_atomic_load(p, __ATOMIC_RELAXED, __HIP_MEMORY_SCOPE_AGENT); }
__device__ __forceinline__ unsigned xb_add(unsigned* p, unsigned v) { return __hip_atomic_fetch_add(p, v, __ATOMIC_RELAXED, __HIP_MEMORY_SCOPE_AGENT); }
__device__ __forceinline__ unsigned xb_xcc_id() { return (unsigned)__builtin_amdgcn_s_getreg((3 << 11) | 20) & 0xFu; }
#define XB_SPIN(cond, bar) do { unsigned _sp = 0; while (cond) { __builtin_amdgcn_s_sleep(1); \
    if ((++_sp & 255u) == 0u) { if (xb_ld(&(bar)[XB_TMO])) break; if (_sp > XB_SPIN_CAP) { atomicAdd(&(bar)[XB_TMO], 1u); break; } } } } while (0)

struct XcdBarrier {
    unsigned* bar; unsigned x;
    volatile LAS unsigned* st;
};

__device__ __forceinline__ XcdBarrier xcd_barrier_post(unsigned* bar, volatile LAS unsigned* st) {
    XcdBarrier b; b.bar = bar; b.x = xb_xcc_id(); b.st = st;
    if (threadIdx.x == 0) (void)xb_add(&bar[XB_XCNT(b.x)], 1u);
    return b;
}
__device__ __forceinline__ void xcd_barrier_complete(unsigned* bar, unsigned x, unsigned& nloc, unsigned& nx) {
    const unsigned G = gridDim.x * gridDim.y * gridDim.z;
    unsigned sum, cnt, mine, sp = 0u;
    for (;;) {
        sum = 0u; cnt = 0u; mine = 0u;
#pragma unroll
        for (unsigned j = 0; j < 16; ++j) { const unsigned c = xb_ld(&bar[XB_XCNT(j)]); sum += c; cnt += (c > 0u) ? 1u : 0u; mine = (j == x) ? c : mine; }
        if (sum == G) break;
        __builtin_amdgcn_s_sleep(1);
        if ((++sp & 255u) == 0u) { if (xb_ld(&bar[XB_TMO])) break; if (sp > XB_SPIN_CAP) { atomicAdd(&bar[XB_TMO], 1u); break; } }
    }
    nloc = mine > 0u ? mine : 1u; nx = cnt > 0u ? cnt : 1u;
}

__device__ __forceinline__ void xcd_barrier(const XcdBarrier& b) {
    asm volatile("s_waitcnt vmcnt(0)" ::: "memory");
    __syncthreads();
    if (threadIdx.x == 0) {
        unsigned* bar = b.bar; asm volatile("" : "+s"(bar));
        __builtin_amdgcn_s_waitcnt(0);
        unsigned nloc = b.st[0], nx = b.st[1];
        if (nloc == 0u) { xcd_barrier_complete(bar, b.x, nloc, nx); b.st[0] = nloc; b.st[1] = nx; }
        const unsigned old = xb_add(&bar[XB_XSUB(b.x)], 1u);
        const unsigned gen = old / nloc;
        if (old + 1u == (gen + 1u) * nloc) {
            __builtin_amdgcn_fence(__ATOMIC_RELEASE, "agent");
            asm volatile("s_waitcnt vmcnt(0)" ::: "memory");
            const unsigned og = xb_add(&bar[XB_TOP], 1u);
            const unsigned tg = og / nx;
            if (og + 1u == (tg + 1u) * nx) xb_add(&bar[XB_TOPGEN], 1u);
            else XB_SPIN(xb_ld(&bar[XB_TOPGEN]) == tg, bar);
            __builtin_amdgcn_fence(__ATOMIC_ACQUIRE, "agent");
            xb_add(&bar[XB_XGEN(b.x)], 1u);
            asm volatile("s_waitcnt vmcnt(0)" ::: "memory");
        } else {
            XB_SPIN(xb_ld(&bar[XB_XGEN(b.x)]) == gen, bar);
            __builtin_amdgcn_fence(__ATOMIC_ACQUIRE, "agent");
            asm volatile("s_waitcnt vmcnt(0)" ::: "memory");
        }
    }
    __syncthreads();
}

constexpr int NPHASE = 24;
template <int PHM> __global__ void __launch_bounds__(NTHR, 2) fwd_kernel(Args A_unused) {
    extern __shared__ __attribute__((aligned(16))) unsigned char lds[];
    cg::grid_group grid = cg::this_grid();
    PG8_LAS unsigned char* glds = (PG8_LAS unsigned char*)lds;
    const int G = GRID;
#define FRESH_TID() int tid_f = threadIdx.x; asm volatile("" : "+v"(tid_f)); const int tid = tid_f, lane = tid & 63, wave = tid >> 6, gw = blockIdx.x * NWAVES + wave, NGW = G * NWAVES, gt = blockIdx.x * NTHR + tid, NGT = G * NTHR; (void)lane; (void)gw; (void)NGW; (void)gt; (void)NGT
    KARGS A0 = *ka_fresh();
#define PHASE_LOCALS() KARGS A = *ka_fresh(); unsigned char* ws = A.ws; unsigned char* C = ws + WS_C; const float* mod = (const float*)(ws + WS_MOD); (void)C; (void)mod
    unsigned char* ws0 = A0.ws;
    volatile LAS unsigned* bst = (volatile LAS unsigned*)((LAS unsigned char*)lds + (LDS_BYTES - 64));
    if (threadIdx.x < 2) bst[threadIdx.x] = 0u;
    __syncthreads();
    XcdBarrier xbar = xcd_barrier_post((unsigned*)(ws0 + WS_XBAR), bst);
    const int lo = A0.ph_lo, hi = A0.ph_hi;
#define KIND(k) ((k) < 2 ? (k) : 2 + (((k) - 2) % 11))
#define IN(k) (((PHM >> KIND(k)) & 1) && lo <= (k) && (k) < hi)
#ifdef SEAM_CG
#define SEAM(k) do { if (IN(k) && IN((k) + 1)) grid.sync(); } while (0)
#else
#define SEAM(k) do { if (IN(k) && IN((k) + 1)) { if ((k) == 0) grid.sync(); else xcd_barrier(xbar); } } while (0)
#endif
    if (IN(0)) { KARGS A = *ka_fresh(); for (int rep = 0; rep < NREP(0); ++rep) { ph0(A, lds); if (REPMASK) __syncthreads(); } } SEAM(0);
    if (IN(1)) { KARGS A = *ka_fresh(); rowpass<0>(A, 0, true, 0, 0, nullptr); } SEAM(1);
    for (int l = 0; l < 2; ++l) {
        const int P = 2 + 11 * l;
        if (IN(P + 0)) {
            PHASE_LOCALS();
            pg8::Gemm g{(const bf16*)(ws + WS_B), (const bf16*)(ws + WS_WIN), M, NPROJ, 1024, 2048, 1 << 20, 0};
            pg8::StaticOrder S; S.init(M, NPROJ, G, (int)blockIdx.x);
            EpiProj E; E.ws = ws; E.out = A.out; E.l = l; E.gq_lat = A.in[15] + l * 256; E.gkv_lat = A.in[17] + l * 128; E.gqn = A.in[24] + l * 64; E.gkn = A.in[25] + l * 64;
            for (int rep = 0; rep < NREP(2); ++rep) { pg8::gemm_phase<EpiProj, pg8::StaticOrder, true, true>(glds, g, S, E); if (rep + 1 < 2 && REPMASK) __syncthreads(); }
            FRESH_TID();
            bf16* ckv = (bf16*)(C + C_CKV) + (size_t)M * 128;
            for (int i = gt; i < 1024 * 128; i += NGT) { const int r = i >> 7, c = i & 127, b = r >> 8, s = r & 255; ckv[i] = (bf16)f2bf(A.in[2][((size_t)(b * 2 + l) * 256 + s) * 128 + c]); }
        }
        SEAM(P + 0);
        if (IN(P + 1)) {
            PHASE_LOCALS();
            { int kq = 256; asm volatile("" : "+s"(kq));
              pg8::Gemm g{(const bf16*)(C + C_QL), (const bf16*)(ws + WS_WUQ), M, 512, kq, 256, 1 << 20, 0}; pg8::StaticOrder S; S.init(M, 512, G, (int)blockIdx.x);
              EpiQa E; E.ws = ws; pg8::gemm_phase<EpiQa, pg8::StaticOrder, true, true>(glds, g, S, E); }
        }
        if (IN(P + 2)) {
            __syncthreads();
            PHASE_LOCALS();
            { int kk = 128; asm volatile("" : "+s"(kk));
              pg8::Gemm g{(const bf16*)(C + C_CKV), (const bf16*)(ws + WS_WUKV), MKVP, 512, kk, 128, 1 << 20, 0}; pg8::StaticOrder S; S.init(MKVP, 512, G, (int)blockIdx.x);
              EpiKv E; E.ws = ws; pg8::gemm_phase<EpiKv, pg8::StaticOrder, true, true>(glds, g, S, E); }
            FRESH_TID();
            const float* sskv = (const float*)(ws + WS_SSKV);
            for (int i = gt; i < MCTX * 32; i += NGT) { const int row = i >> 5, c4 = i & 31; const f32x4 s4 = *(const f32x4*)(sskv + row * 4);
                const float rs = 1.f / sqrtf(((s4[0] + s4[1]) + (s4[2] + s4[3])) * (1.f / 128.f) + EPS);
                f32x4* p = (f32x4*)(A.out + O_CKV + ((size_t)((row >> 8) * 2 + l) * 256 + (row & 255)) * 128) + c4; *p = *p * rs; }
        }
        SEAM(P + 2);
        if (IN(P + 3)) {
            PHASE_LOCALS();
            FRESH_TID();
            volatile unsigned* slot = (volatile unsigned*)(lds + LDS_BYTES - 16);
            for (int rep = 0; rep < NREP(5); ++rep) {
            unsigned* ctr = (unsigned*)(ws + WS_CTR) + l + 2 * rep;
            for (;;) {
                __syncthreads();
                if (tid == 0) *slot = atomicAdd(ctr, 1u);
                __syncthreads();
                const unsigned u = (unsigned)__builtin_amdgcn_readfirstlane((int)*slot);
                if (u >= (unsigned)NU_ATT) break;
                if ((REPMASK & 0x20000) && rep == 1 && u < 16) continue;
                attn_dispatch(A, lds, l, (int)u);
            }
            }
        }
        SEAM(P + 3);
        if (IN(P + 4)) {
            PHASE_LOCALS();
            pg8::Gemm g{(const bf16*)(ws + WS_B), (const bf16*)(ws + WS_WIN) + (size_t)NPROJ * 1024, M, NGATE, 1024, 2048, 1 << 20, 0};
            pg8::StaticOrder S; S.init(M, NGATE, G, (int)blockIdx.x);
            EpiAct<0> E; E.O = (bf16*)C; E.ldc = 4096;
            for (int rep = 0; rep < NREP(6); ++rep) { pg8::gemm_phase<EpiAct<0>, pg8::StaticOrder, true, true>(glds, g, S, E); if (rep + 1 < 2 && REPMASK) __syncthreads(); }
        }
        SEAM(P + 4);
        if (IN(P + 5)) {
            PHASE_LOCALS();
            pg8::Gemm g{(const bf16*)(ws + WS_B) + 1024, (const bf16*)(ws + WS_WB), M, 4096, 256, 2048, 4, 512};
            BranchOrder S; S.c = (int)((blockIdx.x & 7) * 32 + (blockIdx.x >> 3));
            EpiMerge E; E.GT = (const bf16*)C; E.MG = (bf16*)(ws + WS_B);
            pg8::gemm_phase<EpiMerge, BranchOrder, true, true>(glds, g, S, E);
        }
        SEAM(P + 5);
        if (IN(P + 6)) {
            PHASE_LOCALS();
            pg8::Gemm g{(const bf16*)(ws + WS_B), (const bf16*)(ws + WS_WO4), M, 1024, 1024, 2048, 1 << 20, 0};
            pg8::StaticOrder S; S.init(M, 1024, G, (int)blockIdx.x);
            EpiRes E; E.xp = (l == 0) ? A.in[0] : A.out + O_Y; E.xs = (l == 0) ? A.in[1] : A.out + O_Y + (size_t)MCTX * 1024; E.gate = mod + (size_t)l * 5 * 6144 + 2048; E.Z = (float*)C;
            for (int rep = 0; rep < NREP(8); ++rep) { pg8::gemm_phase<EpiRes, pg8::StaticOrder, true, true>(glds, g, S, E); if (REPMASK) __syncthreads(); }
        }
        SEAM(P + 6);
        if (IN(P + 7)) { PHASE_LOCALS(); rowpass<1>(A, l, true, l, 3072, (const float*)C); }
        SEAM(P + 7);
        if (IN(P + 8)) {
            PHASE_LOCALS();
            pg8::Gemm g{(const bf16*)(ws + WS_B), (const bf16*)(ws + WS_WUP), M, FF, 1024, 2048, 1 << 20, 0};
            pg8::StaticOrder S; S.init(M, FF, G, (int)blockIdx.x);
            EpiAct<1> E; E.O = (bf16*)C; E.ldc = 4096;
            for (int rep = 0; rep < NREP(10); ++rep) { pg8::gemm_phase<EpiAct<1>, pg8::StaticOrder, true, true>(glds, g, S, E); if (rep + 1 < 2 && REPMASK) __syncthreads(); }
        }
        SEAM(P + 8);
        if (IN(P + 9)) {
            PHASE_LOCALS();
            pg8::Gemm g{(const bf16*)C, (const bf16*)(ws + WS_WDN), M, 1024, 4096, 4096, 1 << 20, 0};
            pg8::StaticOrder S; S.init(M, 1024, G, (int)blockIdx.x);
            EpiRes E; E.xp = A.out + O_Y; E.xs = A.out + O_Y + (size_t)MCTX * 1024; E.gate = mod + (size_t)l * 5 * 6144 + 5120; E.Z = (float*)(ws + WS_B);
            for (int rep = 0; rep < NREP(11); ++rep) { pg8::gemm_phase<EpiRes, pg8::StaticOrder, true, true>(glds, g, S, E); if (rep + 1 < 2 && REPMASK) __syncthreads(); }
        }
        SEAM(P + 9);
        if (IN(P + 10)) {
            PHASE_LOCALS();
            rowpass<2>(A, l, l == 0, 1, 0, (const float*)(ws + WS_B));
            if (l == 0) { __syncthreads(); FRESH_TID(); conv_weights(A, 1, lds, gw, NGW, wave, lane); }
        }
        if (l == 0) SEAM(P + 10);
    }
#undef IN
#undef SEAM
}

extern "C" void kernel_launch(void* const* d_in, const int* in_sizes, int n_in, void* d_out, int out_size, void* d_ws, size_t ws_size, hipStream_t stream) {
    static int grid = 0;
#ifndef SINGLE_LAUNCH
    static const void* kfn[13] = {(const void*)fwd_kernel<1>, (const void*)fwd_kernel<2>, (const void*)fwd_kernel<4>, (const void*)fwd_kernel<8>, (const void*)fwd_kernel<16>, (const void*)fwd_kernel<32>,
                                  (const void*)fwd_kernel<64>, (const void*)fwd_kernel<128>, (const void*)fwd_kernel<256>, (const void*)fwd_kernel<512>, (const void*)fwd_kernel<1024>, (const void*)fwd_kernel<2048>, (const void*)fwd_kernel<4096>};
#endif
    if (grid == 0) {
        if (n_in != 34 || ws_size < 256 * MiB) { fprintf(stderr, "kernel_launch: unexpected n_in %d / ws_size %zu\n", n_in, ws_size); grid = -1; return; }
        int dev = 0, cus = 0, per_cu = 0;
        hipGetDevice(&dev); hipDeviceGetAttribute(&cus, hipDeviceAttributeMultiprocessorCount, dev);
#ifdef SINGLE_LAUNCH
        if (hipFuncSetAttribute((const void*)fwd_kernel<0x1FFF>, hipFuncAttributeMaxDynamicSharedMemorySize, LDS_BYTES) != hipSuccess) { fprintf(stderr, "kernel_launch: hipFuncSetAttribute failed\n"); grid = -1; return; }
        if (hipOccupancyMaxActiveBlocksPerMultiprocessor(&per_cu, (const void*)fwd_kernel<0x1FFF>, NTHR, LDS_BYTES) != hipSuccess || per_cu < 1) { fprintf(stderr, "kernel_launch: occupancy query gives %d\n", per_cu); per_cu = 1; }
#else
        for (int k = 0; k < 13; ++k) if (hipFuncSetAttribute(kfn[k], hipFuncAttributeMaxDynamicSharedMemorySize, LDS_BYTES) != hipSuccess) { fprintf(stderr, "kernel_launch: hipFuncSetAttribute failed\n"); grid = -1; return; }
        (void)per_cu;
#endif
        (void)hipGetLastError();
        grid = GRID; if (cus != GRID) fprintf(stderr, "kernel_launch: built for %d CUs, device has %d\n", GRID, cus);
    }
    if (grid < 0) return;
    if (hipMemsetAsync((char*)d_ws + WS_CTR, 0, 128 * 1024, stream) != hipSuccess) { fprintf(stderr, "kernel_launch: hipMemsetAsync failed\n"); return; }
    Args a{};
    for (int i = 0; i < 34; ++i) a.in[i] = (const float*)d_in[i];
    a.out = (float*)d_out; a.ws = (unsigned char*)d_ws;
#ifdef SINGLE_LAUNCH
    a.ph_lo = 0; a.ph_hi = NPHASE;
    void* args[] = {&a};
    hipError_t e = hipLaunchCooperativeKernel((const void*)fwd_kernel<0x1FFF>, dim3(grid), dim3(NTHR), args, LDS_BYTES, stream);
    if (e != hipSuccess) fprintf(stderr, "cooperative launch failed: %s (grid %d)\n", hipGetErrorString(e), grid);
#else
    for (int p = 0; p < NPHASE; ++p) {
        a.ph_lo = p; a.ph_hi = p + 1;
        void* args[] = {&a};
        const int kind = p < 2 ? p : 2 + (p - 2) % 11;
        hipError_t e = hipLaunchCooperativeKernel(kfn[kind], dim3(grid), dim3(NTHR), args, LDS_BYTES, stream);
        if (e != hipSuccess) { fprintf(stderr, "launch %d failed: %s\n", p, hipGetErrorString(e)); break; }
    }
#endif
}
```

Measured before the change: 2.084 ms.

## Double query tile per attention unit, LDS-staged transposed stores, drop gate-merge grid sync

Measured after the change: 2.046 ms. About the same (-1.8%).

```diff
diff --git a/kernel.hip b/kernel.hip
--- a/kernel.hip
+++ b/kernel.hip
@@ -168,7 +168,8 @@
 constexpr int MKV = 17408;
 constexpr int MKVP = 18432;
 constexpr float EPS = 1e-6f, ALPHA = 1.4142135623730951f, MLA_SCALE = 0.10206207261596575f * 1.4426950408889634f  , LOG2_BASE = 13.287712379549449f;
-constexpr int LDS_BYTES = 147456;
+constexpr int LDS_BYTES = 149504;
+constexpr int LDS_TSCR = 131072;
 
 #ifndef REPMASK
 #define REPMASK 0
@@ -205,6 +206,27 @@
     p[0] = (bf16)w0; p[ld] = (bf16)(w0 >> 16); p[2 * ld] = (bf16)w1; p[3 * ld] = (bf16)(w1 >> 16);
     p[4 * ld] = (bf16)w2; p[5 * ld] = (bf16)(w2 >> 16); p[6 * ld] = (bf16)w3; p[7 * ld] = (bf16)(w3 >> 16);
 }
+__device__ __forceinline__ void st_tr(unsigned char* lds, int wid, bf16* T, size_t ld, int rowbase, int cbase, int cstride, int fr, int fq, const f32x4& a0, const f32x4& a1, const f32x4& b0, const f32x4& b1) {
+    unsigned* scr = (unsigned*)(lds + LDS_TSCR + wid * 2048);
+    const bool odd = (fr & 1) != 0;
+    const float lo[8] = {a0[0], a0[1], a0[2], a0[3], a1[0], a1[1], a1[2], a1[3]}, hi[8] = {b0[0], b0[1], b0[2], b0[3], b1[0], b1[1], b1[2], b1[3]};
+    unsigned* wp = scr + ((odd ? 32 : 0) + fq * 8) * 8 + (fr >> 1);
+#pragma unroll
+    for (int e = 0; e < 8; ++e) {
+        const float send = odd ? lo[e] : hi[e], mine = odd ? hi[e] : lo[e];
+        const float recv = __builtin_bit_cast(float, __builtin_amdgcn_update_dpp(0, __builtin_bit_cast(int, send), 0xB1, 0xF, 0xF, true));
+        wp[e * 8] = odd ? pk2(recv, mine) : pk2(mine, recv);
+    }
+    asm volatile("" ::: "memory");
+    const int lane = fq * 16 + fr;
+#pragma unroll
+    for (int k = 0; k < 2; ++k) {
+        const int q = lane + 64 * k, cidx = q >> 1, half = q & 1;
+        const u32x4 v = *(const u32x4*)(scr + cidx * 8 + half * 4);
+        *(u32x4*)(T + (size_t)(cbase + cstride * (cidx >> 5) + (cidx & 31)) * ld + rowbase + half * 8) = v;
+    }
+    asm volatile("" ::: "memory");
+}
 __device__ __forceinline__ float sigmoidf_(float x) { return 1.f / (1.f + __expf(-x)); }
 __device__ __forceinline__ float sin_turns(float t) { return __builtin_amdgcn_sinf(t); }
 __device__ __forceinline__ float cos_turns(float t) { return __builtin_amdgcn_cosf(t); }
@@ -214,7 +236,7 @@
 struct EpiBase { static constexpr bool PERM = true, AFTER_DRAIN = false; };
 
 struct EpiProj : EpiBase {
-    unsigned char* ws; float* out; int l;
+    unsigned char* ws; float* out; int l; unsigned char* lds;
     const float *gq_lat, *gkv_lat, *gqn, *gkn;
     __device__ __forceinline__ void operator()(const f32x4 (&acc)[2][2][4][2], const pg8::Unit& u, int wr, int wc, int fr_, int fq_) const {
         int fr = fr_, fq = fq_; asm volatile("" : "+v"(fr), "+v"(fq));
@@ -268,7 +290,7 @@
                         for (int e = 0; e < 4; ++e) { a0[e] *= sigmoidf_(a0[e]); a1[e] *= sigmoidf_(a1[e]); b0[e] *= sigmoidf_(b0[e]); b1[e] *= sigmoidf_(b1[e]); }
                     }
                     if (pn != 4) { bf16* dst = (bf16*)(C + C_RQ + (size_t)(pn - 2) * 8 * MiB) + (size_t)row * 256; *(u32x4*)(dst + c0) = pk8(a0, a1); *(u32x4*)(dst + 128 + c0) = pk8(b0, b1); }
-                    if (pn == 3 || pn == 4) { bf16* T = (bf16*)(C + (pn == 3 ? C_RKT : C_RVT)); st_t8(T, M, c0, row, a0, a1); st_t8(T, M, 128 + c0, row, b0, b1); }
+                    if (pn == 3 || pn == 4) st_tr(lds, wr * 4 + wc, (bf16*)(C + (pn == 3 ? C_RKT : C_RVT)), M, row - fr, wc * 32, 128, fr, fq, a0, a1, b0, b1);
                 } else {
                     const bool qtile = (pn == 6 || pn == 8), normt = (pn >= 8);
                     const bool isv = (!qtile && wc >= 2);
@@ -301,7 +323,7 @@
                     size_t boff; int coff;
                     if (pn == 6) { boff = C_WQ; coff = wc * 64; } else if (pn == 8) { boff = C_GQ; coff = wc * 64; }
                     else { boff = (pn == 7) ? C_WKV : C_GKV; coff = (isv ? 128 : 0) + (wc & 1) * 64; }
-                    if (isv) { bf16* T = (bf16*)(C + (pn == 7 ? C_WVT : C_GVT)); st_t8(T, M, (wc & 1) * 64 + 8 * fq, row, a0, a1); st_t8(T, M, (wc & 1) * 64 + 32 + 8 * fq, row, b0, b1); }
+                    if (isv) st_tr(lds, wr * 4 + wc, (bf16*)(C + (pn == 7 ? C_WVT : C_GVT)), M, row - fr, (wc & 1) * 64, 32, fr, fq, a0, a1, b0, b1);
                     else { bf16* dst = (bf16*)(C + boff) + (size_t)row * 256 + coff + 8 * fq; *(u32x4*)dst = pk8(a0, a1); *(u32x4*)(dst + 32) = pk8(b0, b1); }
                 }
                 asm volatile("" ::: "memory"); __builtin_amdgcn_sched_barrier(0);
@@ -344,7 +366,7 @@
 };
 
 struct EpiKv : EpiBase {
-    unsigned char* ws;
+    unsigned char* ws; unsigned char* lds;
     __device__ __forceinline__ void operator()(const f32x4 (&acc)[2][2][4][2], const pg8::Unit& u, int wr, int wc, int fr_, int fq_) const {
         int fr = fr_, fq = fq_; asm volatile("" : "+v"(fr), "+v"(fq));
         bf16* O = (bf16*)(ws + WS_C + (u.pn == 0 ? C_KN : C_VA));
@@ -359,7 +381,7 @@
                 if (tok) { const f32x4 s4 = *(const f32x4*)(sskv + row * 4); rs = 1.f / sqrtf(((s4[0] + s4[1]) + (s4[2] + s4[3])) * (1.f / 128.f) + EPS); }
                 if (u.pn == 0) { bf16* dst = O + (size_t)row * 256 + wc * 32 + fq * 8;
                     *(u32x4*)dst = pk8(acc[ai][0][m][0] * rs, acc[ai][0][m][1] * rs); *(u32x4*)(dst + 128) = pk8(acc[ai][1][m][0] * rs, acc[ai][1][m][1] * rs); }
-                else { st_t8(O, MKVP, wc * 32 + fq * 8, row, acc[ai][0][m][0] * rs, acc[ai][0][m][1] * rs); st_t8(O, MKVP, 128 + wc * 32 + fq * 8, row, acc[ai][1][m][0] * rs, acc[ai][1][m][1] * rs); }
+                else st_tr(lds, wr * 4 + wc, O, MKVP, row - fr, wc * 32, 128, fr, fq, acc[ai][0][m][0] * rs, acc[ai][0][m][1] * rs, acc[ai][1][m][0] * rs, acc[ai][1][m][1] * rs);
                 asm volatile("" ::: "memory"); __builtin_amdgcn_sched_barrier(0);
             }
     }
@@ -407,7 +429,7 @@
             for (int m = 0; m < 4; ++m) {
                 const int row = u.pm * 256 + ai * 128 + wr * 64 + m * 16 + fr;
                 const bf16* gp = GT + (size_t)row * 4096 + u.pn * 256 + wc * 32 + fq * 8;
-                bf16* mp = MG + (size_t)row * 2048 + ct * 256 + wc * 32 + fq * 8;
+                bf16* mp = MG + (size_t)row * 4096 + ct * 256 + wc * 32 + fq * 8;
 #pragma unroll
                 for (int bj = 0; bj < 2; ++bj) {
                     const u32x4 g = *(const u32x4*)(gp + bj * 128);
@@ -550,16 +572,37 @@
 }
 
 template <int MODE> __device__ __forceinline__ void rowpass(KARGS A, int l, bool do_mod, int modl, int mod_sh_off, const float* zsrc) {
-    int tid_l = threadIdx.x; asm volatile("" : "+v"(tid_l)); const int tid = tid_l, lane = tid & 63, wave = tid >> 6;
+    int tid_l = threadIdx.x; asm volatile("" : "+v"(tid_l)); const int tid = tid_l, lane = tid & 63, wave = __builtin_amdgcn_readfirstlane(tid >> 6);
     const int gw = blockIdx.x * NWAVES + wave, NGW = GRID * NWAVES;
     const float* mod = (const float*)(A.ws + WS_MOD);
     const float* lg = (MODE == 1) ? A.in[28] + l * 1024 : A.in[32] + l * 1024;
     const float* lb = (MODE == 1) ? A.in[29] + l * 1024 : A.in[33] + l * 1024;
+    f32x4 gg[4], bb[4];
+#pragma unroll
+    for (int j = 0; j < 4; ++j) { gg[j] = (MODE != 0) ? *((const f32x4*)lg + lane + 64 * j) : (f32x4){1.f, 1.f, 1.f, 1.f}; bb[j] = (MODE != 0) ? *((const f32x4*)lb + lane + 64 * j) : (f32x4){0.f, 0.f, 0.f, 0.f}; }
+    f32x4 nx[4];
+    {
+        const int m = gw; const float* src = (MODE == 0) ? ((m < MCTX) ? A.in[0] + (size_t)m * 1024 : A.in[1] + (size_t)(m - MCTX) * 1024) : zsrc + (size_t)m * 1024;
+#pragma unroll
+        for (int j = 0; j < 4; ++j) nx[j] = *((const f32x4*)src + lane + 64 * j);
+    }
     for (int m = gw; m < M; m += NGW) {
-        const float* src = (MODE == 0) ? ((m < MCTX) ? A.in[0] + (size_t)m * 1024 : A.in[1] + (size_t)(m - MCTX) * 1024) : zsrc + (size_t)m * 1024;
         f32x4 v[4];
 #pragma unroll
-        for (int j = 0; j < 4; ++j) v[j] = *((const f32x4*)src + lane + 64 * j);
+        for (int j = 0; j < 4; ++j) v[j] = nx[j];
+        const int mn = m + NGW;
+        if (mn < M) {
+            const float* src = (MODE == 0) ? ((mn < MCTX) ? A.in[0] + (size_t)mn * 1024 : A.in[1] + (size_t)(mn - MCTX) * 1024) : zsrc + (size_t)mn * 1024;
+#pragma unroll
+            for (int j = 0; j < 4; ++j) nx[j] = *((const f32x4*)src + lane + 64 * j);
+        }
+        f32x4 sa[4], sc4[4];
+        if (do_mod) {
+            const int mr = (m < MCTX) ? 0 : 1 + ((m - MCTX) >> 11);
+            const float* sh = mod + ((size_t)modl * 5 + mr) * 6144 + mod_sh_off; const float* sc = sh + 1024;
+#pragma unroll
+            for (int j = 0; j < 4; ++j) { sa[j] = *((const f32x4*)sh + lane + 64 * j); sc4[j] = *((const f32x4*)sc + lane + 64 * j); }
+        }
         if (MODE != 0) {
             float s = 0.f;
 #pragma unroll
@@ -570,14 +613,12 @@
             const float rstd = 1.f / sqrtf(wave_sum(s2) * (1.f / 1024.f) + EPS);
             float* yo = A.out + O_Y + (size_t)m * 1024;
 #pragma unroll
-            for (int j = 0; j < 4; ++j) { const f32x4 g = *((const f32x4*)lg + lane + 64 * j), b = *((const f32x4*)lb + lane + 64 * j); v[j] = v[j] * rstd * g + b; *((f32x4*)yo + lane + 64 * j) = v[j]; }
+            for (int j = 0; j < 4; ++j) { v[j] = v[j] * rstd * gg[j] + bb[j]; *((f32x4*)yo + lane + 64 * j) = v[j]; }
         }
         if (do_mod) {
-            const int mr = (m < MCTX) ? 0 : 1 + ((m - MCTX) >> 11);
-            const float* sh = mod + ((size_t)modl * 5 + mr) * 6144 + mod_sh_off; const float* sc = sh + 1024;
             bf16* ho = (bf16*)(A.ws + WS_B + (size_t)m * 4096);
 #pragma unroll
-            for (int j = 0; j < 4; ++j) { const f32x4 a = *((const f32x4*)sh + lane + 64 * j), c = *((const f32x4*)sc + lane + 64 * j); const f32x4 h = v[j] * (c + 1.f) + a;
+            for (int j = 0; j < 4; ++j) { const f32x4 h = v[j] * (sc4[j] + 1.f) + sa[j];
                 u32x2 w; w.x = pk2(h[0], h[1]); w.y = pk2(h[2], h[3]); *((u32x2*)ho + lane + 64 * j) = w; }
         }
     }
@@ -590,96 +631,101 @@
     constexpr int KSTR = DQ + 8, NKS = DQ / 32, VSTR = 72;
     int tid_l = threadIdx.x; asm volatile("" : "+v"(tid_l)); const int tid = tid_l, lane = tid & 63, w = __builtin_amdgcn_readfirstlane(tid >> 6), i = lane & 15, fq = lane >> 4;
     bf16* Kl = (bf16*)lds; bf16* Vl = (bf16*)(lds + 16384);
-    bf16x8 qf[NKS];
-#pragma unroll
-    for (int ks = 0; ks < NKS; ++ks) qf[ks] = *(const bf16x8*)(q + (size_t)(16 * w + i) * qs + 32 * ks + 8 * fq);
-    f32x4 oacc[4];
-#pragma unroll
-    for (int t = 0; t < 4; ++t) oacc[t] = (f32x4){0.f, 0.f, 0.f, 0.f};
-    float mrun = m0, lrun = (fq == 0) ? l0 : 0.f;
+    bf16x8 qf[2][NKS];
+#pragma unroll
+    for (int g = 0; g < 2; ++g)
+#pragma unroll
+        for (int ks = 0; ks < NKS; ++ks) qf[g][ks] = *(const bf16x8*)(q + (size_t)(32 * w + 16 * g + i) * qs + 32 * ks + 8 * fq);
+    f32x4 oacc[2][4];
+#pragma unroll
+    for (int g = 0; g < 2; ++g)
+#pragma unroll
+        for (int t = 0; t < 4; ++t) oacc[g][t] = (f32x4){0.f, 0.f, 0.f, 0.f};
+    float mrun[2] = {m0, m0}, lrun[2]; lrun[0] = (fq == 0) ? l0 : 0.f; lrun[1] = lrun[0];
     const int ntot = s0.nt + s1.nt;
     const int skey = tid >> 3, sc8 = tid & 7, skey2 = tid >> 2, sc4 = tid & 3;
-    u32x4 ak1, ak2 = (u32x4){0u, 0u, 0u, 0u}, av, bk1 = ak2, bk2 = ak2, bv = ak2;
-#define ATT_LOAD(K1, K2, V, TT_) do { const bool in0_ = (TT_) < s0.nt; const ASeg& sg_ = in0_ ? s0 : s1; const int tl_ = in0_ ? (TT_) : ((TT_) - s0.nt); \
-        K1 = *(const u32x4*)(sg_.k1 + (size_t)(tl_ * 64 + skey) * sg_.k1s + 8 * sc8); V = *(const u32x4*)(sg_.v + (size_t)skey * sg_.vs + tl_ * 64 + 8 * sc8); \
-        if (DQ == 96 && tid < 256) K2 = *(const u32x4*)(sg_.k2 + (size_t)(tl_ * 64 + skey2) * sg_.k2s + 8 * sc4); } while (0)
-#define ATT_STORE(K1, K2, V) do { *(u32x4*)(Kl + skey * KSTR + 8 * sc8) = K1; if (DQ == 96 && tid < 256) *(u32x4*)(Kl + skey2 * KSTR + 64 + 8 * sc4) = K2; *(u32x4*)(Vl + skey * VSTR + 8 * sc8) = V; } while (0)
-#define ATT_COMPUTE(TT_) do { \
-         \
-        f32x4 s[4]; \
-_Pragma("unroll") \
-        for (int jt = 0; jt < 4; ++jt) { \
-            s[jt] = (f32x4){0.f, 0.f, 0.f, 0.f}; \
-_Pragma("unroll") \
-            for (int ks = 0; ks < NKS; ++ks) { const bf16x8 kf = *(const bf16x8*)(Kl + (16 * jt + i) * KSTR + 32 * ks + 8 * fq); s[jt] = MFMA16(kf, qf[ks], s[jt]); } \
-        } \
-        if (band && (TT_) < s0.nt) { \
-            const int kb = kpos0 + 64 * (TT_) + 4 * fq; \
-_Pragma("unroll") \
-            for (int jt = 0; jt < 4; ++jt) \
-_Pragma("unroll") \
-                for (int r = 0; r < 4; ++r) { const int dd = qpos - (kb + 16 * jt + r); if (dd > 128 || dd < -128) s[jt][r] = -1e30f; } \
-        } \
-        float mx = -1e30f; \
-_Pragma("unroll") \
-        for (int jt = 0; jt < 4; ++jt) mx = fmaxf(mx, fmaxf(fmaxf(s[jt][0], s[jt][1]), fmaxf(s[jt][2], s[jt][3]))); \
-        mx = fmaxf(mx, __shfl_xor(mx, 16)); mx = fmaxf(mx, __shfl_xor(mx, 32)); \
-        const float mnew = fmaxf(mrun, mx), alpha = __builtin_amdgcn_exp2f(mrun - mnew); \
-        mrun = mnew; \
-        float ps = 0.f; \
-        if (band) { \
-_Pragma("unroll") \
-            for (int jt = 0; jt < 4; ++jt) \
-_Pragma("unroll") \
-                for (int r = 0; r < 4; ++r) { const float p = (s[jt][r] < -1e29f) ? 0.f : __builtin_amdgcn_exp2f(s[jt][r] - mnew); s[jt][r] = p; ps += p; } \
-        } else { \
-_Pragma("unroll") \
-            for (int jt = 0; jt < 4; ++jt) \
-_Pragma("unroll") \
-                for (int r = 0; r < 4; ++r) { const float p = __builtin_amdgcn_exp2f(s[jt][r] - mnew); s[jt][r] = p; ps += p; } \
-        } \
-        lrun = lrun * alpha + ps; \
-_Pragma("unroll") \
-        for (int t = 0; t < 4; ++t) oacc[t] = oacc[t] * alpha; \
-_Pragma("unroll") \
-        for (int k2 = 0; k2 < 2; ++k2) { \
-            u32x4 pw; pw.x = pk2(s[2 * k2][0], s[2 * k2][1]); pw.y = pk2(s[2 * k2][2], s[2 * k2][3]); pw.z = pk2(s[2 * k2 + 1][0], s[2 * k2 + 1][1]); pw.w = pk2(s[2 * k2 + 1][2], s[2 * k2 + 1][3]); \
-            const bf16x8 pb = __builtin_bit_cast(bf16x8, pw); \
-_Pragma("unroll") \
-            for (int t = 0; t < 4; ++t) { \
-                const bf16* vp = Vl + (16 * t + i) * VSTR + 32 * k2 + 4 * fq; \
-                const u32x2 va = *(const u32x2*)vp, vb = *(const u32x2*)(vp + 16); \
-                u32x4 vw; vw.x = va.x; vw.y = va.y; vw.z = vb.x; vw.w = vb.y; \
-                oacc[t] = MFMA16(__builtin_bit_cast(bf16x8, vw), pb, oacc[t]); \
-            } \
-        } \
- \
-} while (0)
-    const int qpos = qpos0 + 16 * w + i;
-    ATT_LOAD(ak1, ak2, av, 0);
-    if (ntot > 1) ATT_LOAD(bk1, bk2, bv, 1);
-    for (int tt = 0; tt < ntot; tt += 2) {
+    u32x4 rk1, rk2 = (u32x4){0u, 0u, 0u, 0u}, rv;
+    {
+        const ASeg& sg = (s0.nt > 0) ? s0 : s1;
+        rk1 = *(const u32x4*)(sg.k1 + (size_t)skey * sg.k1s + 8 * sc8); rv = *(const u32x4*)(sg.v + (size_t)skey * sg.vs + 8 * sc8);
+        if (DQ == 96 && tid < 256) rk2 = *(const u32x4*)(sg.k2 + (size_t)skey2 * sg.k2s + 8 * sc4);
+    }
+    const int qpos = qpos0 + 32 * w + i;
+    for (int tt = 0; tt < ntot; ++tt) {
         __syncthreads();
-        ATT_STORE(ak1, ak2, av);
+        *(u32x4*)(Kl + skey * KSTR + 8 * sc8) = rk1;
+        if (DQ == 96 && tid < 256) *(u32x4*)(Kl + skey2 * KSTR + 64 + 8 * sc4) = rk2;
+        *(u32x4*)(Vl + skey * VSTR + 8 * sc8) = rv;
         __syncthreads();
-        if (tt + 2 < ntot) ATT_LOAD(ak1, ak2, av, tt + 2);
-        ATT_COMPUTE(tt);
         if (tt + 1 < ntot) {
-            __syncthreads();
-            ATT_STORE(bk1, bk2, bv);
-            __syncthreads();
-            if (tt + 3 < ntot) ATT_LOAD(bk1, bk2, bv, tt + 3);
-            ATT_COMPUTE(tt + 1);
-        }
-    }
-#undef ATT_LOAD
-#undef ATT_STORE
-#undef ATT_COMPUTE
-    lrun += __shfl_xor(lrun, 16); lrun += __shfl_xor(lrun, 32);
-    const float inv = 1.f / lrun;
-    bf16* od = o + (size_t)(16 * w + i) * os + 4 * fq;
-#pragma unroll
-    for (int t = 0; t < 4; ++t) { u32x2 wv; wv.x = pk2(oacc[t][0] * inv, oacc[t][1] * inv); wv.y = pk2(oacc[t][2] * inv, oacc[t][3] * inv); *(u32x2*)(od + 16 * t) = wv; }
+            const bool in0 = (tt + 1) < s0.nt; const ASeg& sg = in0 ? s0 : s1; const int tl = in0 ? (tt + 1) : (tt + 1 - s0.nt);
+            rk1 = *(const u32x4*)(sg.k1 + (size_t)(tl * 64 + skey) * sg.k1s + 8 * sc8); rv = *(const u32x4*)(sg.v + (size_t)skey * sg.vs + tl * 64 + 8 * sc8);
+            if (DQ == 96 && tid < 256) rk2 = *(const u32x4*)(sg.k2 + (size_t)(tl * 64 + skey2) * sg.k2s + 8 * sc4);
+        }
+        f32x4 s[2][4];
+#pragma unroll
+        for (int jt = 0; jt < 4; ++jt) {
+            s[0][jt] = (f32x4){0.f, 0.f, 0.f, 0.f}; s[1][jt] = s[0][jt];
+#pragma unroll
+            for (int ks = 0; ks < NKS; ++ks) { const bf16x8 kf = *(const bf16x8*)(Kl + (16 * jt + i) * KSTR + 32 * ks + 8 * fq); s[0][jt] = MFMA16(kf, qf[0][ks], s[0][jt]); s[1][jt] = MFMA16(kf, qf[1][ks], s[1][jt]); }
+        }
+        const bool domask = band && tt < s0.nt;
+        bf16x8 pb[2][2];
+#pragma unroll
+        for (int g = 0; g < 2; ++g) {
+            if (domask) {
+                const int kb = kpos0 + 64 * tt + 4 * fq, qp = qpos + 16 * g;
+#pragma unroll
+                for (int jt = 0; jt < 4; ++jt)
+#pragma unroll
+                    for (int r = 0; r < 4; ++r) { const int dd = qp - (kb + 16 * jt + r); if (dd > 128 || dd < -128) s[g][jt][r] = -1e30f; }
+            }
+            float mx = -1e30f;
+#pragma unroll
+            for (int jt = 0; jt < 4; ++jt) mx = fmaxf(mx, fmaxf(fmaxf(s[g][jt][0], s[g][jt][1]), fmaxf(s[g][jt][2], s[g][jt][3])));
+            mx = fmaxf(mx, __shfl_xor(mx, 16)); mx = fmaxf(mx, __shfl_xor(mx, 32));
+            const float mnew = fmaxf(mrun[g], mx), alpha = __builtin_amdgcn_exp2f(mrun[g] - mnew);
+            mrun[g] = mnew;
+            float ps = 0.f;
+            if (band) {
+#pragma unroll
+                for (int jt = 0; jt < 4; ++jt)
+#pragma unroll
+                    for (int r = 0; r < 4; ++r) { const float p = (s[g][jt][r] < -1e29f) ? 0.f : __builtin_amdgcn_exp2f(s[g][jt][r] - mnew); s[g][jt][r] = p; ps += p; }
+            } else {
+#pragma unroll
+                for (int jt = 0; jt < 4; ++jt)
+#pragma unroll
+                    for (int r = 0; r < 4; ++r) { const float p = __builtin_amdgcn_exp2f(s[g][jt][r] - mnew); s[g][jt][r] = p; ps += p; }
+            }
+            lrun[g] = lrun[g] * alpha + ps;
+#pragma unroll
+            for (int t = 0; t < 4; ++t) oacc[g][t] = oacc[g][t] * alpha;
+#pragma unroll
+            for (int k2 = 0; k2 < 2; ++k2) {
+                u32x4 pw; pw.x = pk2(s[g][2 * k2][0], s[g][2 * k2][1]); pw.y = pk2(s[g][2 * k2][2], s[g][2 * k2][3]); pw.z = pk2(s[g][2 * k2 + 1][0], s[g][2 * k2 + 1][1]); pw.w = pk2(s[g][2 * k2 + 1][2], s[g][2 * k2 + 1][3]);
+                pb[g][k2] = __builtin_bit_cast(bf16x8, pw);
+            }
+        }
+#pragma unroll
+        for (int k2 = 0; k2 < 2; ++k2)
+#pragma unroll
+            for (int t = 0; t < 4; ++t) {
+                const bf16* vp = Vl + (16 * t + i) * VSTR + 32 * k2 + 4 * fq;
+                const u32x2 va = *(const u32x2*)vp, vb = *(const u32x2*)(vp + 16);
+                u32x4 vw; vw.x = va.x; vw.y = va.y; vw.z = vb.x; vw.w = vb.y;
+                const bf16x8 vf = __builtin_bit_cast(bf16x8, vw);
+                oacc[0][t] = MFMA16(vf, pb[0][k2], oacc[0][t]); oacc[1][t] = MFMA16(vf, pb[1][k2], oacc[1][t]);
+            }
+    }
+#pragma unroll
+    for (int g = 0; g < 2; ++g) {
+        float lt = lrun[g]; lt += __shfl_xor(lt, 16); lt += __shfl_xor(lt, 32);
+        const float inv = 1.f / lt;
+        bf16* od = o + (size_t)(32 * w + 16 * g + i) * os + 4 * fq;
+#pragma unroll
+        for (int t = 0; t < 4; ++t) { u32x2 wv; wv.x = pk2(oacc[g][t][0] * inv, oacc[g][t][1] * inv); wv.y = pk2(oacc[g][t][2] * inv, oacc[g][t][3] * inv); *(u32x2*)(od + 16 * t) = wv; }
+    }
 }
 
 __device__ __forceinline__ void ret_unit(KARGS A, unsigned char* lds, int l, bool isctx, int b, int h) {
@@ -811,15 +857,15 @@
     }
 }
 
-constexpr int NU_ATT = 1680;
+constexpr int NU_ATT = 912;
 __device__ __forceinline__ void attn_dispatch(KARGS A, unsigned char* lds, int l, int u) {
     unsigned char* C = A.ws + WS_C; unsigned char* cb = A.ws + WS_CACHE + (size_t)l * CACHE_L;
     bf16* OBASE = (bf16*)(A.ws + WS_B) + 1024;
-    if (u < 16 || (u >= 784 && u < 912)) { const bool rc = (u >= 784); const int v = rc ? u - 784 : u; for (int rr = 0; rr < ((REPMASK & 0x10000) && !rc ? 2 : 1); ++rr) ret_unit(A, lds, l, rc, v >> 2, v & 3); return; }
+    if (u < 16 || (u >= 400 && u < 528)) { const bool rc = (u >= 400); const int v = rc ? u - 400 : u; for (int rr = 0; rr < ((REPMASK & 0x10000) && !rc ? 2 : 1); ++rr) ret_unit(A, lds, l, rc, v >> 2, v & 3); return; }
     int type, b, h, n; bool isctx;
-    if (u < 784) { const int v = (u - 16) & 255; type = (u < 272) ? 0 : (u < 528) ? 2 : 1; b = v >> 6; h = (v >> 4) & 3; n = v & 15; isctx = false; }
-    else { const int v = u - 912; type = v >> 8; b = (v & 255) >> 3; h = (v >> 1) & 3; n = v & 1; isctx = true; }
-    const int T = isctx ? 256 : 2048, base = isctx ? b * 256 : MCTX + b * 2048, q0 = base + 128 * n;
+    if (u < 400) { const int v = (u - 16) & 127; type = (u < 144) ? 0 : (u < 272) ? 2 : 1; b = v >> 5; h = (v >> 3) & 3; n = v & 7; isctx = false; }
+    else { const int v = u - 528; type = v >> 7; b = (v & 127) >> 2; h = v & 3; n = 0; isctx = true; }
+    const int T = isctx ? 256 : 2048, base = isctx ? b * 256 : MCTX + b * 2048, q0 = base + 256 * n;
     ASeg s0, s1; s1.nt = 0; s1.k1 = nullptr; s1.k2 = nullptr; s1.v = nullptr; s1.k1s = 0; s1.k2s = 0; s1.vs = 0;
     if (type == 0) {
         const bf16* KN = (const bf16*)(C + C_KN) + h * 64; const bf16* MVT = (const bf16*)(C + C_MVT) + (size_t)(h * 64) * MKVP; const bf16* KPE = (const bf16*)(C + C_KPE);
@@ -830,12 +876,12 @@
         const int kh = h >> 1; const bool win = (type == 1);
         const bf16* KV = (const bf16*)(C + (win ? C_WKV : C_GKV)) + kh * 64;
         int klo = 0, khi = T;
-        if (win && !isctx) { klo = 128 * (n - 1); if (klo < 0) klo = 0; khi = 128 * (n + 2); if (khi > T) khi = T; }
+        if (win && !isctx) { klo = 256 * n - 128; if (klo < 0) klo = 0; khi = 256 * n + 384; if (khi > T) khi = T; }
         s0.k1 = KV + (size_t)(base + klo) * 256; s0.k1s = 256; s0.k2 = nullptr; s0.k2s = 0; s0.v = (const bf16*)(C + (win ? C_WVT : C_GVT)) + (size_t)(kh * 64) * M + base + klo; s0.vs = M; s0.nt = (khi - klo) / 64;
         if (!isctx) { s1.k1 = (const bf16*)(cb + (win ? CA_WK : CA_GK)) + (size_t)(b * 256) * 128 + kh * 64; s1.k1s = 128; s1.v = (const bf16*)(cb + (win ? CA_WV : CA_GV)) + (size_t)(kh * 64) * 1024 + b * 256; s1.vs = 1024; s1.nt = 4; }
         float m0 = -1e30f, l0 = 0.f;
         if (win) { m0 = A.in[23][l * 4 + h] * 1.4426950408889634f; l0 = 1.f; }
-        attn_unit<64>(lds, (const bf16*)(C + (win ? C_WQ : C_GQ)) + (size_t)q0 * 256 + h * 64, 256, s0, s1, (win && !isctx) ? 1 : 0, 128 * n, klo, m0, l0, OBASE + (size_t)q0 * 2048 + (win ? 512 : 768) + h * 64, 2048);
+        attn_unit<64>(lds, (const bf16*)(C + (win ? C_WQ : C_GQ)) + (size_t)q0 * 256 + h * 64, 256, s0, s1, (win && !isctx) ? 1 : 0, 256 * n, klo, m0, l0, OBASE + (size_t)q0 * 2048 + (win ? 512 : 768) + h * 64, 2048);
     }
 }
 
@@ -937,7 +983,7 @@
             PHASE_LOCALS();
             pg8::Gemm g{(const bf16*)(ws + WS_B), (const bf16*)(ws + WS_WIN), M, NPROJ, 1024, 2048, 1 << 20, 0};
             pg8::StaticOrder S; S.init(M, NPROJ, G, (int)blockIdx.x);
-            EpiProj E; E.ws = ws; E.out = A.out; E.l = l; E.gq_lat = A.in[15] + l * 256; E.gkv_lat = A.in[17] + l * 128; E.gqn = A.in[24] + l * 64; E.gkn = A.in[25] + l * 64;
+            EpiProj E; E.ws = ws; E.out = A.out; E.l = l; E.lds = lds; E.gq_lat = A.in[15] + l * 256; E.gkv_lat = A.in[17] + l * 128; E.gqn = A.in[24] + l * 64; E.gkn = A.in[25] + l * 64;
             for (int rep = 0; rep < NREP(2); ++rep) { pg8::gemm_phase<EpiProj, pg8::StaticOrder, true, true>(glds, g, S, E); if (rep + 1 < 2 && REPMASK) __syncthreads(); }
             FRESH_TID();
             bf16* ckv = (bf16*)(C + C_CKV) + (size_t)M * 128;
@@ -955,7 +1001,7 @@
             PHASE_LOCALS();
             { int kk = 128; asm volatile("" : "+s"(kk));
               pg8::Gemm g{(const bf16*)(C + C_CKV), (const bf16*)(ws + WS_WUKV), MKVP, 512, kk, 128, 1 << 20, 0}; pg8::StaticOrder S; S.init(MKVP, 512, G, (int)blockIdx.x);
-              EpiKv E; E.ws = ws; pg8::gemm_phase<EpiKv, pg8::StaticOrder, true, true>(glds, g, S, E); }
+              EpiKv E; E.ws = ws; E.lds = lds; pg8::gemm_phase<EpiKv, pg8::StaticOrder, true, true>(glds, g, S, E); }
             FRESH_TID();
             const float* sskv = (const float*)(ws + WS_SSKV);
             for (int i = gt; i < MCTX * 32; i += NGT) { const int row = i >> 5, c4 = i & 31; const f32x4 s4 = *(const f32x4*)(sskv + row * 4);
@@ -984,28 +1030,28 @@
         if (IN(P + 4)) {
             PHASE_LOCALS();
             pg8::Gemm g{(const bf16*)(ws + WS_B), (const bf16*)(ws + WS_WIN) + (size_t)NPROJ * 1024, M, NGATE, 1024, 2048, 1 << 20, 0};
-            pg8::StaticOrder S; S.init(M, NGATE, G, (int)blockIdx.x);
+            BranchOrder S; S.c = (int)((blockIdx.x & 7) * 32 + (blockIdx.x >> 3));
             EpiAct<0> E; E.O = (bf16*)C; E.ldc = 4096;
-            for (int rep = 0; rep < NREP(6); ++rep) { pg8::gemm_phase<EpiAct<0>, pg8::StaticOrder, true, true>(glds, g, S, E); if (rep + 1 < 2 && REPMASK) __syncthreads(); }
-        }
-        SEAM(P + 4);
+            for (int rep = 0; rep < NREP(6); ++rep) { pg8::gemm_phase<EpiAct<0>, BranchOrder, true, true>(glds, g, S, E); if (REPMASK) __syncthreads(); }
+            asm volatile("s_waitcnt vmcnt(0)" ::: "memory"); __syncthreads();
+        }
         if (IN(P + 5)) {
             PHASE_LOCALS();
             pg8::Gemm g{(const bf16*)(ws + WS_B) + 1024, (const bf16*)(ws + WS_WB), M, 4096, 256, 2048, 4, 512};
             BranchOrder S; S.c = (int)((blockIdx.x & 7) * 32 + (blockIdx.x >> 3));
-            EpiMerge E; E.GT = (const bf16*)C; E.MG = (bf16*)(ws + WS_B);
+            EpiMerge E; E.GT = (const bf16*)C; E.MG = (bf16*)C;
             pg8::gemm_phase<EpiMerge, BranchOrder, true, true>(glds, g, S, E);
         }
         SEAM(P + 5);
         if (IN(P + 6)) {
             PHASE_LOCALS();
-            pg8::Gemm g{(const bf16*)(ws + WS_B), (const bf16*)(ws + WS_WO4), M, 1024, 1024, 2048, 1 << 20, 0};
+            pg8::Gemm g{(const bf16*)C, (const bf16*)(ws + WS_WO4), M, 1024, 1024, 4096, 1 << 20, 0};
             pg8::StaticOrder S; S.init(M, 1024, G, (int)blockIdx.x);
-            EpiRes E; E.xp = (l == 0) ? A.in[0] : A.out + O_Y; E.xs = (l == 0) ? A.in[1] : A.out + O_Y + (size_t)MCTX * 1024; E.gate = mod + (size_t)l * 5 * 6144 + 2048; E.Z = (float*)C;
+            EpiRes E; E.xp = (l == 0) ? A.in[0] : A.out + O_Y; E.xs = (l == 0) ? A.in[1] : A.out + O_Y + (size_t)MCTX * 1024; E.gate = mod + (size_t)l * 5 * 6144 + 2048; E.Z = (float*)(ws + WS_B);
             for (int rep = 0; rep < NREP(8); ++rep) { pg8::gemm_phase<EpiRes, pg8::StaticOrder, true, true>(glds, g, S, E); if (REPMASK) __syncthreads(); }
         }
         SEAM(P + 6);
-        if (IN(P + 7)) { PHASE_LOCALS(); rowpass<1>(A, l, true, l, 3072, (const float*)C); }
+        if (IN(P + 7)) { PHASE_LOCALS(); rowpass<1>(A, l, true, l, 3072, (const float*)(ws + WS_B)); }
         SEAM(P + 7);
         if (IN(P + 8)) {
             PHASE_LOCALS();
```
